# Kernel tuning notes

Hardware: AMD Instinct MI355X
Metric: run time of the kernel (lower is better)

Reference implementation:

```python
"""Hybrid bidirectional encoder trunk, DEPTH layers.

Every layer (macaron):
  x = x + 1/2 * SwiGLU_1(RMSNorm(x))
  x = x + Mixer_l(RMSNorm(x))
  x = x + 1/2 * SwiGLU_2(RMSNorm(x))
Even layers: Mixer = W_out[ shortconv_A || GQA_B ] from one combined input projection.
  A: B * conv3( C * h ) (centred depthwise width-3 conv over positions).
  B: grouped-query attention, per-head RMS-normalised q/k, 2-D axial rotary
     (row = t // GRID_W, col = t % GRID_W), bidirectional, 128-query blocks.
Odd layers: Mixer = W_out[ pool_C || sgu_D ] from one combined input projection.
  C: four channel groups, centred window mean (radius 1,2,4,8) minus token,
     cumulative-sum form, per-group linear map, per-channel scale.
  D: gMLP spatial gating in 128-position chunks: u * (W_s norm(v) + b).
Final RMSNorm.
Input x: (BATCH, SEQ, D_MODEL) float32. Output: (BATCH, SEQ, D_MODEL).
"""
import jax, jax.numpy as jnp
from jax import lax


D_MODEL = 1024
BATCH = 16
SEQ = 2048
DEPTH = 4

GRID_W = 64
HEAD_DIM = 64
N_Q_HEADS = 8
N_KV_HEADS = 2
Q_PER_KV = N_Q_HEADS // N_KV_HEADS
ATTN_WIDTH = N_Q_HEADS * HEAD_DIM
KV_WIDTH = N_KV_HEADS * HEAD_DIM
ROPE_THETA = 10000.0
Q_BLOCK = 128
CONV_WIDTH = D_MODEL // 2
POOL_WINDOWS = (2, 4, 8, 16)
N_POOL_GROUPS = 4
POOL_WIDTH = D_MODEL // 2
POOL_GROUP = POOL_WIDTH // N_POOL_GROUPS
SGU_WIDTH = D_MODEL // 2
N_SGU_GROUPS = 4
SGU_GROUP = SGU_WIDTH // N_SGU_GROUPS
SGU_CHUNK = 128
D_FF = 2816
EPS = 1e-6
EVEN_IN = 3 * CONV_WIDTH + ATTN_WIDTH + 2 * KV_WIDTH
EVEN_SPLITS = (CONV_WIDTH, 2 * CONV_WIDTH, 3 * CONV_WIDTH,
               3 * CONV_WIDTH + ATTN_WIDTH, 3 * CONV_WIDTH + ATTN_WIDTH + KV_WIDTH)
EVEN_MIX = CONV_WIDTH + ATTN_WIDTH
ODD_IN = POOL_WIDTH + 2 * SGU_WIDTH
ODD_SPLITS = (POOL_WIDTH, POOL_WIDTH + SGU_WIDTH)
ODD_MIX = POOL_WIDTH + SGU_WIDTH


def rms_norm(x, g):
    xf = x.astype(jnp.float32)
    y = xf * lax.rsqrt(jnp.mean(xf * xf, axis=-1, keepdims=True) + EPS)
    return (y * g.astype(jnp.float32)).astype(x.dtype)


def swiglu(x, w_in, w_out):
    g, u = jnp.split(x @ w_in, 2, axis=-1)
    return (jax.nn.silu(g) * u) @ w_out


def axial_rope_tables(seq):
    rows = seq // GRID_W
    r_idx, c_idx = jnp.meshgrid(jnp.arange(rows), jnp.arange(GRID_W), indexing='ij')
    r_idx = r_idx.reshape(-1).astype(jnp.float32)
    c_idx = c_idx.reshape(-1).astype(jnp.float32)
    n_freq = HEAD_DIM // 4
    inv = ROPE_THETA ** (-jnp.arange(n_freq, dtype=jnp.float32) / n_freq)
    ang = jnp.concatenate([r_idx[:, None] * inv, c_idx[:, None] * inv], axis=-1)
    return jnp.cos(ang), jnp.sin(ang)


def apply_rope(x, cos, sin):
    b, s, h, d = x.shape
    xf = x.astype(jnp.float32).reshape(b, s, h, d // 2, 2)
    x0, x1 = xf[..., 0], xf[..., 1]
    c = cos[None, :, None, :]
    sn = sin[None, :, None, :]
    out = jnp.stack([x0 * c - x1 * sn, x0 * sn + x1 * c], axis=-1)
    return out.reshape(b, s, h, d).astype(x.dtype)


def blocked_gqa(q, k, v):
    b, s, _, _ = q.shape
    nblk = s // Q_BLOCK
    qb = q.reshape(b, nblk, Q_BLOCK, N_KV_HEADS, Q_PER_KV, HEAD_DIM).transpose(1, 0, 2, 3, 4, 5)
    scale = HEAD_DIM ** -0.5

    def one_block(qi):
        sc = jnp.einsum('bqkgd,bskd->bkgqs', qi, k).astype(jnp.float32) * scale
        p = jax.nn.softmax(sc, axis=-1).astype(v.dtype)
        return jnp.einsum('bkgqs,bskd->bqkgd', p, v)

    o = lax.map(one_block, qb)
    return o.transpose(1, 0, 2, 3, 4, 5).reshape(b, s, ATTN_WIDTH)


def short_conv(h, w):
    hp = jnp.pad(h, ((0, 0), (1, 1), (0, 0)))
    return hp[:, :-2] * w[0] + hp[:, 1:-1] * w[1] + hp[:, 2:] * w[2]


def even_mixer(h, w_in, conv_w, q_g, k_g, w_out, cos, sin):
    b, s, _ = h.shape
    gate_b, gate_c, hc, q, k, v = jnp.split(h @ w_in, list(EVEN_SPLITS), axis=-1)
    a_out = gate_b * short_conv(gate_c * hc, conv_w)
    q = apply_rope(rms_norm(q.reshape(b, s, N_Q_HEADS, HEAD_DIM), q_g), cos, sin)
    k = apply_rope(rms_norm(k.reshape(b, s, N_KV_HEADS, HEAD_DIM), k_g), cos, sin)
    v = v.reshape(b, s, N_KV_HEADS, HEAD_DIM)
    b_out = blocked_gqa(q, k, v)
    return jnp.concatenate([a_out, b_out], axis=-1) @ w_out


def multiscale_pool(p):
    b, s, _ = p.shape
    pf = p.astype(jnp.float32)
    cs = jnp.concatenate([jnp.zeros((b, 1, POOL_WIDTH), jnp.float32), jnp.cumsum(pf, axis=1)], axis=1)
    t = jnp.arange(s)
    outs = []
    for gi, w in enumerate(POOL_WINDOWS):
        r = w // 2
        lo = jnp.maximum(t - r, 0)
        hi = jnp.minimum(t + r, s - 1)
        sl = slice(gi * POOL_GROUP, (gi + 1) * POOL_GROUP)
        csg = cs[:, :, sl]
        win = csg[:, hi + 1] - csg[:, lo]
        cnt = (hi - lo + 1).astype(jnp.float32)[None, :, None]
        outs.append(win / cnt - pf[:, :, sl])
    return jnp.concatenate(outs, axis=-1).astype(p.dtype)


def chunked_sgu(u, v, norm_g, w_s, b_s):
    b, s, _ = u.shape
    v = rms_norm(v, norm_g)
    n = s // SGU_CHUNK
    vc = v.reshape(b, n, SGU_CHUNK, N_SGU_GROUPS, SGU_GROUP)
    mixed = jnp.einsum('gpq,bnqgc->bnpgc', w_s, vc) + b_s.T[None, None, :, :, None]
    return u * mixed.reshape(b, s, SGU_WIDTH)


def odd_mixer(h, w_in, pool_w, pool_scale, sgu_norm, sgu_w, sgu_b, w_out):
    b, s, _ = h.shape
    p, u, v = jnp.split(h @ w_in, list(ODD_SPLITS), axis=-1)
    pooled = multiscale_pool(p).reshape(b, s, N_POOL_GROUPS, POOL_GROUP)
    c_out = jnp.einsum('bsgc,gcd->bsgd', pooled, pool_w).reshape(b, s, POOL_WIDTH) * pool_scale
    d_out = chunked_sgu(jax.nn.gelu(u), jax.nn.gelu(v), sgu_norm, sgu_w, sgu_b)
    return jnp.concatenate([c_out, d_out], axis=-1) @ w_out


def setup_inputs(seed: int = 0) -> dict:
    key = jax.random.key(seed)
    ks = jax.random.split(key, 24)
    n_even = (DEPTH + 1) // 2
    n_odd = DEPTH // 2
    f32 = jnp.float32

    def nrm(k, shape, scale):
        return jax.random.normal(k, shape, f32) * scale

    def gain(k, shape):
        return 1.0 + 0.02 * jax.random.normal(k, shape, f32)

    return {
        'x': jax.random.normal(ks[0], (BATCH, SEQ, D_MODEL), f32),
        'ffn1_norm': gain(ks[1], (DEPTH, D_MODEL)),
        'ffn1_w_in': nrm(ks[2], (DEPTH, D_MODEL, 2 * D_FF), D_MODEL ** -0.5),
        'ffn1_w_out': nrm(ks[3], (DEPTH, D_FF, D_MODEL), D_FF ** -0.5),
        'mix_norm': gain(ks[4], (DEPTH, D_MODEL)),
        'ffn2_norm': gain(ks[5], (DEPTH, D_MODEL)),
        'ffn2_w_in': nrm(ks[6], (DEPTH, D_MODEL, 2 * D_FF), D_MODEL ** -0.5),
        'ffn2_w_out': nrm(ks[7], (DEPTH, D_FF, D_MODEL), D_FF ** -0.5),
        'ev_w_in': nrm(ks[8], (n_even, D_MODEL, EVEN_IN), D_MODEL ** -0.5),
        'ev_conv_w': nrm(ks[9], (n_even, 3, CONV_WIDTH), 3 ** -0.5),
        'ev_q_norm': gain(ks[10], (n_even, HEAD_DIM)),
        'ev_k_norm': gain(ks[11], (n_even, HEAD_DIM)),
        'ev_w_out': nrm(ks[12], (n_even, EVEN_MIX, D_MODEL), EVEN_MIX ** -0.5),
        'od_w_in': nrm(ks[13], (n_odd, D_MODEL, ODD_IN), D_MODEL ** -0.5),
        'od_pool_w': nrm(ks[14], (n_odd, N_POOL_GROUPS, POOL_GROUP, POOL_GROUP), POOL_GROUP ** -0.5),
        'od_pool_scale': 1.0 + 0.1 * jax.random.normal(ks[15], (n_odd, POOL_WIDTH), f32),
        'od_sgu_norm': gain(ks[16], (n_odd, SGU_WIDTH)),
        'od_sgu_w': nrm(ks[17], (n_odd, N_SGU_GROUPS, SGU_CHUNK, SGU_CHUNK), SGU_CHUNK ** -0.5),
        'od_sgu_b': 1.0 + 0.01 * jax.random.normal(ks[18], (n_odd, N_SGU_GROUPS, SGU_CHUNK), f32),
        'od_w_out': nrm(ks[19], (n_odd, ODD_MIX, D_MODEL), ODD_MIX ** -0.5),
        'final_norm': gain(ks[20], (D_MODEL,)),
    }


def reference(x, ffn1_norm, ffn1_w_in, ffn1_w_out, mix_norm, ffn2_norm, ffn2_w_in, ffn2_w_out,
              ev_w_in, ev_conv_w, ev_q_norm, ev_k_norm, ev_w_out,
              od_w_in, od_pool_w, od_pool_scale, od_sgu_norm, od_sgu_w, od_sgu_b, od_w_out,
              final_norm):
    s = x.shape[1]
    cos, sin = axial_rope_tables(s)
    for layer in range(DEPTH):
        x = x + 0.5 * swiglu(rms_norm(x, ffn1_norm[layer]), ffn1_w_in[layer], ffn1_w_out[layer])
        h = rms_norm(x, mix_norm[layer])
        j = layer // 2
        if layer % 2 == 0:
            x = x + even_mixer(h, ev_w_in[j], ev_conv_w[j], ev_q_norm[j], ev_k_norm[j], ev_w_out[j], cos, sin)
        else:
            x = x + odd_mixer(h, od_w_in[j], od_pool_w[j], od_pool_scale[j], od_sgu_norm[j],
                              od_sgu_w[j], od_sgu_b[j], od_w_out[j])
        x = x + 0.5 * swiglu(rms_norm(x, ffn2_norm[layer]), ffn2_w_in[layer], ffn2_w_out[layer])
    return rms_norm(x, final_norm)
```

## Files before the change

kernel.hip:

```cpp
#include <hip/hip_runtime.h>
#include <hip/hip_cooperative_groups.h>
#include <hip/hip_bf16.h>
#include <cstdio>
#include <cstdint>
#include <cmath>
namespace pg8 {
#define PG8_LAS __attribute__((address_space(3)))
typedef unsigned short bf16_t;
typedef short bf16x8 __attribute__((ext_vector_type(8)));
typedef float f32x4 __attribute__((ext_vector_type(4)));
typedef unsigned u32x4 __attribute__((ext_vector_type(4)));
constexpr int BM = 256, BK = 64, HALF = 128, HTB = HALF * BK * 2  , STAGE_BYTES = 8 * HTB, NXCD = 8, WGM = 8;

__host__ __device__ __forceinline__ int lds_byte(int r, int c) { const int st = (r >> 4) * 2 + (c >> 5), rr = r & 15, cc = c & 31, ob = rr * 64 + cc * 2; return st * 1024 + (ob ^ (((ob >> 9) & 1) << 5)); }
__host__ __device__ __forceinline__ void stage_rc(int b, int& R, int& C) { const int st = b / 1024, sb = b % 1024, swz = sb ^ (((sb >> 9) & 1) << 5); R = (st >> 1) * 16 + swz / 64; C = (st & 1) * 32 + (swz % 64) / 2; }
__host__ __device__ __forceinline__ int perm32(int rho) { const int n = rho >> 4, i = rho & 15; return 8 * (i >> 2) + 4 * n + (i & 3); }

struct Unit { int pm, pn; };
struct Gemm { const bf16_t* A; const bf16_t* Bt; int M, N, K; };

struct StaticOrder {
    int nM, nN, nwg, G, c;
    __host__ __device__ void init(int M, int N, int G_, int c_) { nM = M / BM; nN = N / BM; nwg = nM * nN; G = G_; c = c_; }
    __host__ __device__ bool next(int i, Unit& u) const {
        const long L = (long)i * G + c; if (L >= nwg) return false;
        int wgid = (int)L; { const int q = nwg / NXCD, r = nwg % NXCD, xcd = wgid % NXCD, off = wgid / NXCD; wgid = (xcd < r ? xcd * (q + 1) : r * (q + 1) + (xcd - r) * q) + off; }
        const int nig = WGM * nN, gid = wgid / nig, fm = gid * WGM, gsz = (nM - fm) < WGM ? (nM - fm) : WGM;
        u.pm = fm + ((wgid % nig) % gsz); u.pn = (wgid % nig) / gsz; return true;
    }
    __device__ __forceinline__ void a_ready(const Unit&) const {}
    __device__ __forceinline__ void done(const Unit&) const {}
};
__device__ __forceinline__ unsigned cvt_pk_bf16(float lo, float hi) { unsigned r; asm volatile("v_cvt_pk_bf16_f32 %0, %1, %2" : "=v"(r) : "v"(lo), "v"(hi)); return r; }
typedef float f32x2 __attribute__((ext_vector_type(2)));
__device__ __forceinline__ float row_rs(const float* ssq, int row) { const f32x4 p = *(const f32x4*)(ssq + 4 * (size_t)row); return __builtin_amdgcn_rsqf(((p[0] + p[1]) + (p[2] + p[3])) * (1.0f / 1024.0f) + 1e-6f); }
__device__ __forceinline__ float silu_f(float g) { return g * __builtin_amdgcn_rcpf(1.0f + __builtin_amdgcn_exp2f(-1.4426950408889634f * g)); }
struct EpiSwiGLU {
    static constexpr bool PERM = true, AFTER_DRAIN = false;
    bf16_t* O; int ldc; const float* ssq;
    __device__ __forceinline__ void operator()(const f32x4 (&acc)[2][2][4][2], const Unit& u, int wr, int wc, int fr, int fq) const {
        const int row0 = u.pm * BM + wr * 64 + fr, col0 = u.pn * HALF + wc * 32 + 8 * fq;
#pragma unroll
        for (int ai = 0; ai < 2; ++ai)
#pragma unroll
            for (int m = 0; m < 4; ++m) { const int row = row0 + ai * HALF + m * 16; const float rs = row_rs(ssq, row);
                const f32x4 g0 = acc[ai][0][m][0] * rs, g1 = acc[ai][0][m][1] * rs, u0 = acc[ai][1][m][0] * rs, u1 = acc[ai][1][m][1] * rs;
                u32x4 w; w.x = cvt_pk_bf16(silu_f(g0[0]) * u0[0], silu_f(g0[1]) * u0[1]); w.y = cvt_pk_bf16(silu_f(g0[2]) * u0[2], silu_f(g0[3]) * u0[3]);
                w.z = cvt_pk_bf16(silu_f(g1[0]) * u1[0], silu_f(g1[1]) * u1[1]); w.w = cvt_pk_bf16(silu_f(g1[2]) * u1[2], silu_f(g1[3]) * u1[3]);
                *(u32x4*)(O + (size_t)row * ldc + col0) = w; }
    }
};
struct EpiRowScale {
    static constexpr bool PERM = true, AFTER_DRAIN = false;
    bf16_t* O; int ldc; const float* ssq;
    __device__ __forceinline__ void operator()(const f32x4 (&acc)[2][2][4][2], const Unit& u, int wr, int wc, int fr, int fq) const {
        const int row0 = u.pm * BM + wr * 64 + fr, col0 = u.pn * BM + wc * 32 + 8 * fq;
#pragma unroll
        for (int ai = 0; ai < 2; ++ai)
#pragma unroll
            for (int m = 0; m < 4; ++m) { const int row = row0 + ai * HALF + m * 16; const float rs = row_rs(ssq, row); bf16_t* rowp = O + (size_t)row * ldc + col0;
#pragma unroll
                for (int bj = 0; bj < 2; ++bj) { const f32x4 v0 = acc[ai][bj][m][0] * rs, v1 = acc[ai][bj][m][1] * rs;
                    u32x4 w; w.x = cvt_pk_bf16(v0[0], v0[1]); w.y = cvt_pk_bf16(v0[2], v0[3]); w.z = cvt_pk_bf16(v1[0], v1[1]); w.w = cvt_pk_bf16(v1[2], v1[3]);
                    *(u32x4*)(rowp + bj * HALF) = w; } }
    }
};
struct EpiResid {
    static constexpr bool PERM = true, AFTER_DRAIN = false;
    bf16_t* xb; float* ssq_out; float alpha;
    __device__ __forceinline__ void operator()(const f32x4 (&acc)[2][2][4][2], const Unit& u, int wr, int wc, int fr, int fq) const {
        PG8_LAS float* P = (PG8_LAS float*)(STAGE_BYTES);
        const int row0 = u.pm * BM + wr * 64 + fr, col0 = u.pn * BM + wc * 32 + 8 * fq;
#pragma unroll
        for (int ai = 0; ai < 2; ++ai)
#pragma unroll
            for (int m = 0; m < 4; ++m) { const int row = row0 + ai * HALF + m * 16; bf16_t* rowp = xb + (size_t)row * 1024 + col0; float s = 0.f;
#pragma unroll
                for (int bj = 0; bj < 2; ++bj) { const u32x4 b = *(const u32x4*)(rowp + bj * HALF);
                    const f32x4 b0 = {__builtin_bit_cast(float, b.x << 16), __builtin_bit_cast(float, b.x & 0xffff0000u), __builtin_bit_cast(float, b.y << 16), __builtin_bit_cast(float, b.y & 0xffff0000u)};
                    const f32x4 b1 = {__builtin_bit_cast(float, b.z << 16), __builtin_bit_cast(float, b.z & 0xffff0000u), __builtin_bit_cast(float, b.w << 16), __builtin_bit_cast(float, b.w & 0xffff0000u)};
                    const f32x4 o0 = b0 + acc[ai][bj][m][0] * alpha, o1 = b1 + acc[ai][bj][m][1] * alpha;
                    s += ((o0[0] * o0[0] + o0[1] * o0[1]) + (o0[2] * o0[2] + o0[3] * o0[3])) + ((o1[0] * o1[0] + o1[1] * o1[1]) + (o1[2] * o1[2] + o1[3] * o1[3]));
                    u32x4 w; w.x = cvt_pk_bf16(o0[0], o0[1]); w.y = cvt_pk_bf16(o0[2], o0[3]); w.z = cvt_pk_bf16(o1[0], o1[1]); w.w = cvt_pk_bf16(o1[2], o1[3]);
                    *(u32x4*)(rowp + bj * HALF) = w; }
                s += __shfl_xor(s, 16); s += __shfl_xor(s, 32);
                if (fq == 0) P[(ai * HALF + wr * 64 + m * 16 + fr) * 4 + wc] = s;
                if (m & 1) asm volatile("" ::: "memory"); }
        asm volatile("s_waitcnt lgkmcnt(0)" ::: "memory"); __builtin_amdgcn_s_barrier(); asm volatile("" ::: "memory");
        int t = threadIdx.x; asm volatile("" : "+v"(t));
        if (t < 256) { const f32x4 p = *(const PG8_LAS f32x4*)(P + 4 * t); ssq_out[(size_t)(u.pm * BM + t) * 4 + u.pn] = (p[0] + p[1]) + (p[2] + p[3]); }
    }
};

template <class Epi, class Sched, bool ALIGN_EPI = false, bool SP2 = false>
__device__ __forceinline__ void gemm_phase(PG8_LAS unsigned char* lds, const Gemm g, const Sched& S, const Epi& E) {
    int tid_ = threadIdx.x; asm volatile("" : "+v"(tid_));
    const int tid = tid_, wid = __builtin_amdgcn_readfirstlane(tid >> 6), lane = tid & 63, wr = wid >> 2, wc = wid & 3, fr = lane & 15, fq = lane >> 4;
    const int K = g.K, nt = K / BK;
    unsigned voffA[2], voffB[2];
#pragma unroll
    for (int i = 0; i < 2; ++i) { int R, C; stage_rc(tid * 16 + i * 8192, R, C); const int Rb = Epi::PERM ? ((R & ~31) + perm32(R & 31)) : R;
        voffA[i] = (unsigned)(R * K + C) * 2u; voffB[i] = (unsigned)(Rb * K + C) * 2u; }
    const size_t kstep = (size_t)(BK * 2);
    const size_t hstep = (size_t)HALF * K * 2;
    const size_t tstep = 2 * hstep;
    const unsigned ldsw = (unsigned)wid * 1024u;
    const int aoff = lds_byte(wr * 64 + fr, fq * 8), boff = lds_byte(wc * 32 + fr, fq * 8);
#define PG8_SA(b, h) (((b) * 2 + (h)) * HTB)
#define PG8_SB(b, h) ((4 + (b) * 2 + (h)) * HTB)
#define PG8_STAGE(bufoff, gbase, voff) do { _Pragma("unroll") for (int _i = 0; _i < 2; ++_i) \
        __builtin_amdgcn_global_load_lds((const unsigned*)((const char*)(gbase) + (voff)[_i]), (PG8_LAS unsigned*)(lds + (bufoff) + ldsw + _i * 8192), 16, 0, 0); } while (0)
#define PG8_LDA(dst, b, h) do { _Pragma("unroll") for (int m = 0; m < 4; ++m) _Pragma("unroll") for (int k = 0; k < 2; ++k) dst[m][k] = *(const PG8_LAS bf16x8*)(lds + PG8_SA(b, h) + aoff + m * 2048 + k * 1024); } while (0)
#define PG8_LDB(dst, b, h) do { _Pragma("unroll") for (int n = 0; n < 2; ++n) _Pragma("unroll") for (int k = 0; k < 2; ++k) dst[n][k] = *(const PG8_LAS bf16x8*)(lds + PG8_SB(b, h) + boff + n * 2048 + k * 1024); } while (0)
#define PG8_MMA(ai, bj, At, Bt) do { __builtin_amdgcn_s_setprio(1); _Pragma("unroll") for (int m = 0; m < 4; ++m) _Pragma("unroll") for (int n = 0; n < 2; ++n) _Pragma("unroll") for (int k = 0; k < 2; ++k) \
        acc[ai][bj][m][n] = __builtin_amdgcn_mfma_f32_16x16x32_bf16(Bt[n][k], At[m][k], acc[ai][bj][m][n], 0, 0, 0); __builtin_amdgcn_s_setprio(0); } while (0)
#define PG8_WAIT_V(n) asm volatile("s_waitcnt vmcnt(" #n ")" ::: "memory")
#define PG8_WAIT_L(n) asm volatile("s_waitcnt lgkmcnt(" #n ")" ::: "memory")
#define PG8_BAR __builtin_amdgcn_s_barrier()
#define PG8_SCHED __builtin_amdgcn_sched_barrier(0)
    Unit cur, nxt; int ui = 0;
    if (!S.next(0, cur)) return;
    f32x4 acc[2][2][4][2];
#pragma unroll
    for (int a = 0; a < 2; ++a)
#pragma unroll
        for (int b = 0; b < 2; ++b)
#pragma unroll
            for (int m = 0; m < 4; ++m)
#pragma unroll
                for (int n = 0; n < 2; ++n) acc[a][b][m][n] = (f32x4){0.f, 0.f, 0.f, 0.f};
    bf16x8 At[4][2], B0[2][2], B1[2][2];
    const char* cA = (const char*)g.A + (size_t)cur.pm * tstep; const char* cB = (const char*)g.Bt + (size_t)cur.pn * tstep;
    S.a_ready(cur);
    if constexpr (SP2) {
        PG8_STAGE(PG8_SB(0, 0), cB, voffB); PG8_STAGE(PG8_SB(0, 1), cB + hstep, voffB); PG8_STAGE(PG8_SA(0, 0), cA, voffA); PG8_STAGE(PG8_SA(0, 1), cA + hstep, voffA);
        if (wr == 1) PG8_BAR;
        PG8_WAIT_V(2); PG8_BAR;
        PG8_STAGE(PG8_SB(1, 0), cB + kstep, voffB); PG8_STAGE(PG8_SA(1, 0), cA + kstep, voffA); PG8_STAGE(PG8_SB(1, 1), cB + hstep + kstep, voffB);
        PG8_WAIT_V(6); PG8_BAR;
    } else {
        PG8_STAGE(PG8_SB(0, 0), cB, voffB); PG8_STAGE(PG8_SA(0, 0), cA, voffA); PG8_STAGE(PG8_SB(0, 1), cB + hstep, voffB); PG8_STAGE(PG8_SA(0, 1), cA + hstep, voffA);
        if (wr == 1) PG8_BAR;
        PG8_WAIT_V(4); PG8_BAR;
        PG8_STAGE(PG8_SB(1, 0), cB + kstep, voffB); PG8_STAGE(PG8_SA(1, 0), cA + kstep, voffA); PG8_STAGE(PG8_SB(1, 1), cB + hstep + kstep, voffB);
        PG8_WAIT_V(6); PG8_BAR;
    }
    for (;;) {
        const bool has_next = S.next(ui + 1, nxt);
        const char* nA = has_next ? (const char*)g.A + (size_t)nxt.pm * tstep : cA; const char* nB = has_next ? (const char*)g.Bt + (size_t)nxt.pn * tstep : cB;
        for (int t = 0; t < nt; t += 2) {
            const bool last = (t == nt - 2);
            const char* a1 = cA + (size_t)(t + 1) * kstep;
            const char* a2 = last ? nA : cA + (size_t)(t + 2) * kstep; const char* b2 = last ? nB : cB + (size_t)(t + 2) * kstep;
            const char* a3 = a2 + kstep; const char* b3 = b2 + kstep;
            if (last && has_next) S.a_ready(nxt);
            if constexpr (SP2) {
            PG8_LDB(B0, 0, 0); PG8_LDB(B1, 0, 1); PG8_SCHED; PG8_LDA(At, 0, 0); PG8_STAGE(PG8_SA(1, 1), a1 + hstep, voffA);
            PG8_WAIT_V(8); PG8_WAIT_L(0); PG8_BAR; PG8_MMA(0, 0, At, B0); PG8_MMA(0, 1, At, B1); PG8_BAR; PG8_SCHED;
            PG8_LDA(At, 0, 1); PG8_STAGE(PG8_SB(0, 0), b2, voffB); PG8_STAGE(PG8_SB(0, 1), b2 + hstep, voffB); PG8_STAGE(PG8_SA(0, 0), a2, voffA);
            PG8_WAIT_V(8); PG8_WAIT_L(0); PG8_BAR; PG8_MMA(1, 0, At, B0); PG8_MMA(1, 1, At, B1); PG8_BAR; PG8_SCHED;
            PG8_LDB(B0, 1, 0); PG8_LDB(B1, 1, 1); PG8_SCHED; PG8_LDA(At, 1, 0); PG8_STAGE(PG8_SA(0, 1), a2 + hstep, voffA);
            PG8_WAIT_V(8); PG8_WAIT_L(0); PG8_BAR; PG8_MMA(0, 0, At, B0); PG8_MMA(0, 1, At, B1); PG8_BAR; PG8_SCHED;
            PG8_LDA(At, 1, 1); PG8_STAGE(PG8_SB(1, 0), b3, voffB); PG8_STAGE(PG8_SB(1, 1), b3 + hstep, voffB); PG8_STAGE(PG8_SA(1, 0), a3, voffA);
            PG8_WAIT_V(8); PG8_WAIT_L(0); PG8_BAR; PG8_MMA(1, 0, At, B0); PG8_MMA(1, 1, At, B1); PG8_BAR; PG8_SCHED;
            } else {
            PG8_LDB(B0, 0, 0); PG8_SCHED; PG8_LDA(At, 0, 0); PG8_STAGE(PG8_SA(1, 1), a1 + hstep, voffA);
            PG8_WAIT_L(8); PG8_BAR; PG8_WAIT_L(0); PG8_MMA(0, 0, At, B0); PG8_BAR; PG8_SCHED;
            PG8_LDB(B1, 0, 1); PG8_STAGE(PG8_SB(0, 0), b2, voffB);
            PG8_BAR; PG8_WAIT_L(0); PG8_MMA(0, 1, At, B1); PG8_BAR;
            PG8_LDA(At, 0, 1); PG8_STAGE(PG8_SA(0, 0), a2, voffA);
            PG8_BAR; PG8_WAIT_L(0); PG8_MMA(1, 0, At, B0); PG8_BAR; PG8_SCHED;
            PG8_STAGE(PG8_SB(0, 1), b2 + hstep, voffB);
            PG8_WAIT_V(6); PG8_BAR; PG8_MMA(1, 1, At, B1); PG8_BAR;
            PG8_LDB(B0, 1, 0); PG8_SCHED; PG8_LDA(At, 1, 0); PG8_STAGE(PG8_SA(0, 1), a2 + hstep, voffA);
            PG8_WAIT_L(8); PG8_BAR; PG8_WAIT_L(0); PG8_MMA(0, 0, At, B0); PG8_BAR; PG8_SCHED;
            PG8_LDB(B1, 1, 1); PG8_STAGE(PG8_SB(1, 0), b3, voffB);
            PG8_BAR; PG8_WAIT_L(0); PG8_MMA(0, 1, At, B1); PG8_BAR;
            PG8_LDA(At, 1, 1); PG8_STAGE(PG8_SA(1, 0), a3, voffA);
            PG8_BAR; PG8_WAIT_L(0); PG8_MMA(1, 0, At, B0); PG8_BAR; PG8_SCHED;
            PG8_STAGE(PG8_SB(1, 1), b3 + hstep, voffB);
            PG8_WAIT_V(6); PG8_BAR; PG8_MMA(1, 1, At, B1); PG8_BAR;
            }
        }
        if constexpr (ALIGN_EPI) { if (wr == 0) PG8_BAR; }
        if constexpr (!Epi::AFTER_DRAIN) { E(acc, cur, wr, wc, fr, fq); S.done(cur); }
        if (!has_next) break;
#pragma unroll
        for (int a = 0; a < 2; ++a)
#pragma unroll
            for (int b = 0; b < 2; ++b)
#pragma unroll
                for (int m = 0; m < 4; ++m)
#pragma unroll
                    for (int n = 0; n < 2; ++n) acc[a][b][m][n] = (f32x4){0.f, 0.f, 0.f, 0.f};
        cur = nxt; cA = nA; cB = nB; ++ui;
        if constexpr (ALIGN_EPI) { if (wr == 1) PG8_BAR; }
    }
    PG8_WAIT_V(0);
    if constexpr (!ALIGN_EPI) { if (wr == 0) PG8_BAR; }
    PG8_BAR;
    if constexpr (Epi::AFTER_DRAIN) { E.fused(acc, cur, wr, wc, fr, fq, lds, wid, lane); S.done(cur); }
#undef PG8_SA
#undef PG8_SB
#undef PG8_STAGE
#undef PG8_LDA
#undef PG8_LDB
#undef PG8_MMA
#undef PG8_WAIT_V
#undef PG8_WAIT_L
#undef PG8_BAR
#undef PG8_SCHED
}
}
namespace attn_body {
using bf16=__hip_bfloat16;
using bf16x8=__attribute__((ext_vector_type(8)))short;
using s16x4=__attribute__((ext_vector_type(4)))short;
using f32x16=__attribute__((ext_vector_type(16)))float;
using u32x4=__attribute__((ext_vector_type(4)))unsigned;
constexpr int BATCH=16,NHEAD=8,SEQ=2048,D=64,PQ=2304,PO=1024;
constexpr int NW=8,QBLK=32,QB=QBLK*NW,KVBLK=64,NQB=SEQ/QB;
constexpr int ATTN_UNIT_ROWS=QB;
__device__ __forceinline__ int crow(int r,int hi){return (r&3)+8*(r>>2)+4*hi;}
#define SBAR() __builtin_amdgcn_sched_barrier(0)
__device__ __forceinline__ void cmask(f32x16&p0,f32x16&p1,int jb,int qrel,int hi){
  const float NEG=-INFINITY; int kb=64*jb+4*hi;
  #pragma unroll
  for(int r=0;r<16;++r){int kv=kb+(r&3)+8*(r>>2); if(kv>qrel)p0[r]=NEG; if(kv+32>qrel)p1[r]=NEG;}
}

constexpr int NSLOT=3, SLOTB=8192;
constexpr int LDS_K=0, LDS_V=NSLOT*SLOTB, LDS_WS=2*NSLOT*SLOTB, LDS_OST=LDS_WS+NW*64*4, LDS_BYTES=LDS_OST+NW*4096;
constexpr float C2=0.125f*1.4426950408889634f;
__device__ __forceinline__ void glds16(const void*gsrc,unsigned lds_dst){unsigned keep;
  asm volatile("s_mov_b32 %0, m0\n\ts_mov_b32 m0, %2\n\ts_nop 0\n\tglobal_load_lds_dwordx4 %1, off\n\ts_mov_b32 m0, %0":"=&s"(keep):"v"(gsrc),"s"(lds_dst):"memory");}
__device__ __forceinline__ float max3f(float a,float b,float c){float r;asm("v_max3_f32 %0, %1, %2, %3":"=v"(r):"v"(a),"v"(b),"v"(c));return r;}
__device__ __forceinline__ float max2f(float a,float b){float r;asm("v_max_f32_e32 %0, %1, %2":"=v"(r):"v"(a),"v"(b));return r;}
__device__ __forceinline__ float fadd_s(float a,float b){float r;asm("v_add_f32_e32 %0, %1, %2":"=v"(r):"v"(a),"v"(b));return r;}
__device__ __forceinline__ float fsub_s(float a,float b){float r;asm("v_sub_f32_e32 %0, %1, %2":"=v"(r):"v"(a),"v"(b));return r;}
typedef float f32x2_t __attribute__((ext_vector_type(2))); typedef __bf16 bf16x2_t __attribute__((ext_vector_type(2)));
__device__ __forceinline__ unsigned cvtpk_s(float lo,float hi){f32x2_t v={lo,hi};bf16x2_t b=__builtin_convertvector(v,bf16x2_t);return __builtin_bit_cast(unsigned,b);}
#define WAIT_BAR(N) asm volatile("s_waitcnt vmcnt(" #N ") lgkmcnt(0)\n\ts_barrier":::"memory")

__device__ __forceinline__ void qkt(f32x16&p0,f32x16&p1,const char*Kslot,const bf16x8*qr,const f32x16&negm,int r32,int hi){
  const char*kb=Kslot+hi*1024+r32*16;
  #pragma unroll
  for(int d0=0;d0<4;++d0){
    const bf16x8 b0=*reinterpret_cast<const bf16x8*>(kb+d0*2048);
    const bf16x8 b1=*reinterpret_cast<const bf16x8*>(kb+d0*2048+512);
    if(d0==0){p0=__builtin_amdgcn_mfma_f32_32x32x16_bf16(b0,qr[0],negm,0,0,0);p1=__builtin_amdgcn_mfma_f32_32x32x16_bf16(b1,qr[0],negm,0,0,0);}
    else{p0=__builtin_amdgcn_mfma_f32_32x32x16_bf16(b0,qr[d0],p0,0,0,0);p1=__builtin_amdgcn_mfma_f32_32x32x16_bf16(b1,qr[d0],p1,0,0,0);}}
}
typedef __attribute__((address_space(3))) const char* lds_cptr;
typedef short v4i16_t __attribute__((ext_vector_type(4)));
__device__ __forceinline__ void kload8(bf16x8*kf,lds_cptr kp){
  kf[0]=*(const __attribute__((address_space(3))) bf16x8*)(kp);      kf[1]=*(const __attribute__((address_space(3))) bf16x8*)(kp+512);
  kf[2]=*(const __attribute__((address_space(3))) bf16x8*)(kp+2048); kf[3]=*(const __attribute__((address_space(3))) bf16x8*)(kp+2560);
  kf[4]=*(const __attribute__((address_space(3))) bf16x8*)(kp+4096); kf[5]=*(const __attribute__((address_space(3))) bf16x8*)(kp+4608);
  kf[6]=*(const __attribute__((address_space(3))) bf16x8*)(kp+6144); kf[7]=*(const __attribute__((address_space(3))) bf16x8*)(kp+6656);
}
__device__ __forceinline__ void kload2(bf16x8*kf,lds_cptr kp,int j){ kf[2*j]=*(const __attribute__((address_space(3))) bf16x8*)(kp+j*2048); kf[2*j+1]=*(const __attribute__((address_space(3))) bf16x8*)(kp+j*2048+512); }
__device__ __forceinline__ s16x4 vtr(lds_cptr p){ return __builtin_bit_cast(s16x4,__builtin_amdgcn_ds_read_tr16_b64_v4i16((__attribute__((address_space(3))) v4i16_t*)p)); }
__device__ __forceinline__ float rowmax(const f32x16&p0,const f32x16&p1){
  float a=max3f(p0[0],p0[1],p1[0]),b=max3f(p0[2],p0[3],p1[1]);a=max3f(a,p1[2],p1[3]);
  #pragma unroll
  for(int r=4;r<16;r+=4){a=max3f(a,p0[r],p0[r+1]);b=max3f(b,p0[r+2],p0[r+3]);a=max3f(a,p1[r],p1[r+1]);b=max3f(b,p1[r+2],p1[r+3]);}
  const float m=max2f(a,b);
  auto rr=__builtin_amdgcn_permlane32_swap(__float_as_uint(m),__float_as_uint(m),false,false);
  return max2f(__uint_as_float(rr[0]),__uint_as_float(rr[1]));
}
__device__ __forceinline__ void pv(f32x16*o,int vb,bf16x8 pa0,bf16x8 pa1,bf16x8 pa2,bf16x8 pa3){
  #pragma unroll
  for(int d0=0;d0<2;++d0){s16x4 lo[4],hi[4];
    #pragma unroll
    for(int ks=0;ks<4;++ks){
      asm volatile("ds_read_b64_tr_b16 %0,%1 offset:%c2":"=&v"(lo[ks]):"v"(vb),"i"(d0*4096+ks*1024):"memory");
      asm volatile("ds_read_b64_tr_b16 %0,%1 offset:%c2":"=&v"(hi[ks]):"v"(vb),"i"(d0*4096+ks*1024+512):"memory");}
    asm volatile("s_waitcnt lgkmcnt(0)":::"memory");SBAR();
    #define PK(k) (bf16x8){lo[k][0],lo[k][1],lo[k][2],lo[k][3],hi[k][0],hi[k][1],hi[k][2],hi[k][3]}
    o[d0]=__builtin_amdgcn_mfma_f32_32x32x16_bf16(pa0,PK(0),o[d0],0,0,0);
    o[d0]=__builtin_amdgcn_mfma_f32_32x32x16_bf16(pa1,PK(1),o[d0],0,0,0);
    o[d0]=__builtin_amdgcn_mfma_f32_32x32x16_bf16(pa2,PK(2),o[d0],0,0,0);
    o[d0]=__builtin_amdgcn_mfma_f32_32x32x16_bf16(pa3,PK(3),o[d0],0,0,0);
    #undef PK
  }
}

#ifndef ATTN_STORE16
#define ATTN_STORE16(p,v) (*(u32x4*)(p)=(v))
#endif
template<int THRL> __device__ __forceinline__ void attn_unit(int b,int qb,const bf16*Q,const bf16*__restrict__ K,const bf16*__restrict__ V,bf16*O,char*shm){
  int tid_=threadIdx.x; asm volatile("":"+v"(tid_)); const int tid=tid_,lane=tid&63,r32=lane&31,hi=lane>>5; const int wid=__builtin_amdgcn_readfirstlane(tid>>6);
  const long rowbase=(long)b*SEQ; const int q0=qb*QB;
  const bf16*Qw=Q+(rowbase+q0+wid*QBLK)*PQ;
  const bf16*Kh=K+rowbase*PQ,*Vh=V+rowbase*PQ;
  const unsigned lds0=(unsigned)(uintptr_t)shm;
  float*wsf=(float*)(shm+LDS_WS)+wid*64;
  const bf16*ksrc=Kh+(long)lane*PQ+wid*8;
  const bf16*vsrc=Vh+(long)(16*(wid&3)+(lane>>2))*PQ+(wid>>2)*32+(lane&3)*8;
  const unsigned kdst=lds0+LDS_K+wid*1024, vdst=lds0+LDS_V+wid*1024;
  #define DMA_K(t,slot) glds16(ksrc+(long)(t)*KVBLK*PQ,(unsigned)__builtin_amdgcn_readfirstlane(kdst+(slot)))
  #define DMA_V(t,slot) glds16(vsrc+(long)(t)*KVBLK*PQ,(unsigned)__builtin_amdgcn_readfirstlane(vdst+(slot)))
  const int vb0=(int)(lds0+LDS_V)+((lane>>4)&1)*32+(lane&3)*8+(4*hi+((lane&15)>>2))*64;
  const char*Kbase=shm+LDS_K; bf16x8 kf[8];
  const lds_cptr shm3=(lds_cptr)shm; const lds_cptr kp0=shm3+LDS_K+hi*1024+r32*16; const lds_cptr vp0=shm3+LDS_V+((lane>>4)&1)*32+(lane&3)*8+(4*hi+((lane&15)>>2))*64;
  int NT=SEQ/KVBLK; asm volatile("":"+s"(NT));
  DMA_K(0,0);DMA_V(0,0);DMA_K(1,SLOTB);
  bf16x8 qr[4];
  #pragma unroll
  for(int d0=0;d0<4;++d0)qr[d0]=*reinterpret_cast<const bf16x8*>(&Qw[(long)r32*PQ+d0*16+hi*8]);
  float mhat=0.f,l_reg=0.f;f32x16 o[2];o[0]=f32x16{};o[1]=f32x16{};f32x16 negm=f32x16{};asm volatile("":"+v"(negm));
    #define CMASK(P0,P1,t) do{}while(0)
  bool resc=false;
  #define START(P0,P1) do{ const float rm=rowmax(P0,P1); resc=false; \
    { const float dl=rm; mhat=fadd_s(mhat,dl); \
      _Pragma("unroll") for(int r=0;r<16;++r){P0[r]=fsub_s(P0[r],dl);P1[r]=fsub_s(P1[r],dl);} \
      _Pragma("unroll") for(int r=0;r<16;++r)negm[r]=-mhat; asm volatile("":"+v"(negm)); } \
    _Pragma("unroll") for(int r=0;r<16;++r)P0[r]=__builtin_amdgcn_exp2f(P0[r]); }while(0)
  #define RESC() do{ if(resc){ asm volatile("s_waitcnt lgkmcnt(0)":::"memory"); \
      _Pragma("unroll") for(int d_=0;d_<2;++d_) _Pragma("unroll") for(int r=0;r<16;++r)o[d_][r]*=wsf[crow(r,hi)]; } }while(0)
  f32x16 pA0,pA1,pB0,pB1;
  int sl_prev=0,sl_cur=0,sl_next=SLOTB;
  #define ROT() do{sl_prev=sl_cur;sl_cur=sl_next;sl_next=(sl_next==(NSLOT-1)*SLOTB)?0:sl_next+SLOTB;}while(0)
  DMA_K(2,2*SLOTB);
  WAIT_BAR(3);
  qkt(pA0,pA1,Kbase,qr,negm,r32,hi);asm volatile("s_nop 15\n\ts_nop 7":"+v"(pA0),"+v"(pA1));CMASK(pA0,pA1,0);
  START(pA0,pA1);
  _Pragma("unroll") for(int r=0;r<16;++r)pA1[r]=__builtin_amdgcn_exp2f(pA1[r]);
  WAIT_BAR(0);
  DMA_K(3,0);DMA_V(1,SLOTB);
  ROT();
  kload8(kf,kp0+sl_cur);
  WAIT_BAR(2);
  s16x4 vlo[8],vhi[8]; u32x4 pw0,pw1,pw2,pw3;
  #define PKW(P,B) cvtpk_s(P[B],P[B+1])
  #define PAF(k) __builtin_bit_cast(bf16x8,pw##k)
  #define VFR(i) (bf16x8){vlo[i][0],vlo[i][1],vlo[i][2],vlo[i][3],vhi[i][0],vhi[i][1],vhi[i][2],vhi[i][3]}
  #define PIN(x) asm volatile("":"+v"(x))
  #define MX3(a,b,c) __builtin_fmaxf(__builtin_fmaxf((a),(b)),(c))
  #define GAPA(MF,A0,A1,A2,A3,W0,W1,PW) do{ MF; sacc+=A0; sacc+=A1; sacc+=A2; sacc+=A3; PIN(sacc); W0; W1; PIN(PW); SBAR(); }while(0)
  #define EX(v) __builtin_amdgcn_exp2f(v)
  #define GAPB(MF,X,B) do{ MF; X[B]=EX(X[B]); X[B+1]=EX(X[B+1]); X[B+2]=EX(X[B+2]); X[B+3]=EX(X[B+3]); PIN(X); SBAR(); }while(0)
  #define VRD(i) do{ vlo[i]=vtr(vp_+(((i)>>2)*4096+((i)&3)*1024)); vhi[i]=vtr(vp_+(((i)>>2)*4096+((i)&3)*1024+512)); }while(0)
  #define KRD(G,j) do{ if(G){ kload2(kf,kp0+sl_next,j); SBAR(); } }while(0)
  #define STEP(C0,C1,P0,P1,t,GK,GV,GL) do{ SBAR(); \
    const lds_cptr vp_=vp0+sl_prev; \
    VRD(0); SBAR(); float sacc=(P0[0]+P0[1]); \
    GAPA(C0=__builtin_amdgcn_mfma_f32_32x32x16_bf16(kf[0],qr[0],negm,0,0,0), P0[2],P0[3],P0[4],P0[5],     pw0[0]=PKW(P0,0), pw0[1]=PKW(P0,2), pw0); \
    VRD(4); SBAR(); GAPA(C1=__builtin_amdgcn_mfma_f32_32x32x16_bf16(kf[1],qr[0],negm,0,0,0), P0[6],P0[7],P0[8],P0[9],     pw0[2]=PKW(P0,4), pw0[3]=PKW(P0,6), pw0); \
    VRD(1); SBAR(); GAPA(C0=__builtin_amdgcn_mfma_f32_32x32x16_bf16(kf[2],qr[1],C0,0,0,0),   P0[10],P0[11],P0[12],P0[13], pw1[0]=PKW(P0,8), pw1[1]=PKW(P0,10), pw1); \
    VRD(5); SBAR(); GAPA(C1=__builtin_amdgcn_mfma_f32_32x32x16_bf16(kf[3],qr[1],C1,0,0,0),   P0[14],P0[15],P1[0],P1[1],   pw1[2]=PKW(P0,12),pw1[3]=PKW(P0,14), pw1); \
    VRD(2); SBAR(); GAPA(C0=__builtin_amdgcn_mfma_f32_32x32x16_bf16(kf[4],qr[2],C0,0,0,0),   P1[2],P1[3],P1[4],P1[5],     pw2[0]=PKW(P1,0), pw2[1]=PKW(P1,2), pw2); \
    VRD(6); SBAR(); GAPA(C1=__builtin_amdgcn_mfma_f32_32x32x16_bf16(kf[5],qr[2],C1,0,0,0),   P1[6],P1[7],P1[8],P1[9],     pw2[2]=PKW(P1,4), pw2[3]=PKW(P1,6), pw2); \
    VRD(3); SBAR(); GAPA(C0=__builtin_amdgcn_mfma_f32_32x32x16_bf16(kf[6],qr[3],C0,0,0,0),   P1[10],P1[11],P1[12],P1[13], pw3[0]=PKW(P1,8), pw3[1]=PKW(P1,10), pw3); \
    VRD(7); SBAR(); GAPA(C1=__builtin_amdgcn_mfma_f32_32x32x16_bf16(kf[7],qr[3],C1,0,0,0),   P1[14],P1[15],0.f,0.f,       pw3[2]=PKW(P1,12),pw3[3]=PKW(P1,14), pw3); \
    l_reg+=sacc; \
    if(GK){DMA_K((t)+3,sl_cur);} if(GV){DMA_V((t)+1,sl_next);} \
    CMASK(C0,C1,t); \
    { float a=MX3(C0[0],C0[1],C1[0]),b=MX3(C0[2],C0[3],C1[1]); a=MX3(a,C1[2],C1[3]); \
      _Pragma("unroll") for(int r=4;r<16;r+=4){a=MX3(a,C0[r],C0[r+1]);b=MX3(b,C0[r+2],C0[r+3]);a=MX3(a,C1[r],C1[r+1]);b=MX3(b,C1[r+2],C1[r+3]);} \
      float rm=__builtin_fmaxf(a,b); { auto rr=__builtin_amdgcn_permlane32_swap(__float_as_uint(rm),__float_as_uint(rm),false,false); rm=__builtin_fmaxf(__uint_as_float(rr[0]),__uint_as_float(rr[1])); } \
      resc=false; \
      if(__builtin_expect(__any(rm>(float)THRL),0)){ const float dl=__builtin_fmaxf(rm,0.f); mhat+=dl; \
        _Pragma("unroll") for(int r=0;r<16;++r){C0[r]-=dl;C1[r]-=dl;} \
        _Pragma("unroll") for(int r=0;r<16;++r)negm[r]=-mhat; asm volatile("":"+v"(negm)); \
        const float f=__builtin_amdgcn_exp2f(-dl); l_reg*=f; if(hi==0)wsf[r32]=f; resc=true; } } \
    SBAR(); \
    GAPB(o[0]=__builtin_amdgcn_mfma_f32_32x32x16_bf16(PAF(0),VFR(0),o[0],0,0,0), C0,0); \
    GAPB(o[1]=__builtin_amdgcn_mfma_f32_32x32x16_bf16(PAF(0),VFR(4),o[1],0,0,0), C0,4); \
    KRD(GL,0); GAPB(o[0]=__builtin_amdgcn_mfma_f32_32x32x16_bf16(PAF(1),VFR(1),o[0],0,0,0), C0,8); \
    KRD(GL,1); GAPB(o[1]=__builtin_amdgcn_mfma_f32_32x32x16_bf16(PAF(1),VFR(5),o[1],0,0,0), C0,12); \
    KRD(GL,2); GAPB(o[0]=__builtin_amdgcn_mfma_f32_32x32x16_bf16(PAF(2),VFR(2),o[0],0,0,0), C1,0); \
    KRD(GL,3); GAPB(o[1]=__builtin_amdgcn_mfma_f32_32x32x16_bf16(PAF(2),VFR(6),o[1],0,0,0), C1,4); \
    GAPB(o[0]=__builtin_amdgcn_mfma_f32_32x32x16_bf16(PAF(3),VFR(3),o[0],0,0,0), C1,8); \
    GAPB(o[1]=__builtin_amdgcn_mfma_f32_32x32x16_bf16(PAF(3),VFR(7),o[1],0,0,0), C1,12); \
    }while(0)
  int t=1;
  #undef CMASK
  #define CMASK(P0,P1,t) do{}while(0)
  for(;t+5<NT;t+=2){
    STEP(pB0,pB1,pA0,pA1,t,true,true,true);     WAIT_BAR(2); RESC(); ROT();
    STEP(pA0,pA1,pB0,pB1,t+1,true,true,true);   WAIT_BAR(2); RESC(); ROT();
  }
  #undef CMASK
  #define CMASK(P0,P1,t) do{}while(0)
  #define ENDW(tt) do{ if((tt)+3<NT){WAIT_BAR(2);} else if((tt)+2<NT){WAIT_BAR(1);} else {WAIT_BAR(0);} }while(0)
  for(;t+1<NT;t+=2){
    STEP(pB0,pB1,pA0,pA1,t,(t+3<NT),(t+1<NT),(t+1<NT));       ENDW(t);   RESC(); ROT();
    STEP(pA0,pA1,pB0,pB1,t+1,(t+4<NT),(t+2<NT),(t+2<NT));     ENDW(t+1); RESC(); ROT();
  }
  STEP(pB0,pB1,pA0,pA1,NT-1,false,false,false); RESC();
  { float sacc=pB0[0]+pB0[1]; _Pragma("unroll") for(int r=2;r<16;++r)sacc+=pB0[r]; _Pragma("unroll") for(int r=0;r<16;++r)sacc+=pB1[r]; l_reg+=sacc;
    pw0=(u32x4){PKW(pB0,0),PKW(pB0,2),PKW(pB0,4),PKW(pB0,6)};pw1=(u32x4){PKW(pB0,8),PKW(pB0,10),PKW(pB0,12),PKW(pB0,14)};pw2=(u32x4){PKW(pB1,0),PKW(pB1,2),PKW(pB1,4),PKW(pB1,6)};pw3=(u32x4){PKW(pB1,8),PKW(pB1,10),PKW(pB1,12),PKW(pB1,14)};
    SBAR(); pv(o,vb0+sl_cur,PAF(0),PAF(1),PAF(2),PAF(3)); }
  #undef PKW
  #undef PAF
  #undef VFR
  #undef PIN
  #undef MX3
  #undef GAPA
  #undef GAPB
  #undef EX
  #undef VRD
  #undef KRD
  #undef STEP
  #undef ENDW
  {auto rr=__builtin_amdgcn_permlane32_swap(__float_as_uint(l_reg),__float_as_uint(l_reg),false,false);l_reg=__uint_as_float(rr[0])+__uint_as_float(rr[1]);}
  if(hi==0)wsf[32+r32]=l_reg;asm volatile("s_waitcnt lgkmcnt(0)":::"memory");
  float rli[16];
  #pragma unroll
  for(int r=0;r<16;++r)rli[r]=__builtin_amdgcn_rcpf(wsf[32+crow(r,hi)]);
  bf16*Ow=O+(rowbase+q0+wid*QBLK)*PO;
  { bf16*stg=(bf16*)(shm+LDS_OST)+wid*2048;
    #pragma unroll
    for(int r=0;r<16;++r){const int orow=crow(r,hi);
      #pragma unroll
      for(int d0=0;d0<2;++d0)stg[orow*64+d0*32+r32]=__float2bfloat16(o[d0][r]*rli[r]);}
    asm volatile("s_waitcnt lgkmcnt(0)":::"memory");
    #pragma unroll
    for(int i=0;i<4;++i){const int row=i*8+(lane>>3),ch=lane&7; const u32x4 v=*(const u32x4*)(stg+row*64+ch*8); ATTN_STORE16(Ow+(long)row*PO+ch*8,v);} }
  asm volatile("s_waitcnt lgkmcnt(0)\n\ts_barrier":::"memory");
  #undef DMA_K
  #undef DMA_V
  #undef CMASK
  #undef START
  #undef RESC
  #undef ROT
}
constexpr int ATTN_LDS_BYTES=LDS_BYTES;
#undef SBAR
#undef WAIT_BAR
}
namespace cg = cooperative_groups;
constexpr int NWAVES = 8;
constexpr int M = 32768, DMODEL = 1024, DFF = 2816, SEQ = 2048, EV_IN = 2304, OD_IN = 1536;
constexpr float EPS = 1e-6f;
constexpr size_t MiB = 1u << 20;
constexpr size_t WS_SSQ = 432 * MiB;
constexpr size_t WS_SGUW = 2 * MiB;
constexpr size_t WS_W1T = 4 * MiB;
constexpr size_t WS_W2T = 92 * MiB;
constexpr size_t WS_EVIN = 136 * MiB;
constexpr size_t WS_EVOUT = 145 * MiB;
constexpr size_t WS_ODIN = 149 * MiB;
constexpr size_t WS_ODOUT = 155 * MiB;
constexpr size_t WS_XB = 160 * MiB;
constexpr size_t WS_ACT = 224 * MiB;
constexpr size_t WS_PROJ = 224 * MiB;
constexpr size_t WS_MIX = 368 * MiB;
constexpr size_t WS_BAR = 440 * MiB, BAR_BYTES = 16384;
constexpr size_t WS_END = 441 * MiB;
constexpr int RING_BYTES = 131072, PTAB_BYTES = 4096, MISC_OFF = RING_BYTES + PTAB_BYTES, LDS_BYTES = 147456;

#define GAS __attribute__((address_space(1)))
#define LAS __attribute__((address_space(3)))
typedef unsigned short bf16;
typedef unsigned v4u __attribute__((ext_vector_type(4)));
typedef unsigned v2u __attribute__((ext_vector_type(2)));
typedef float f32x4 __attribute__((ext_vector_type(4)));
typedef short bf16x8 __attribute__((ext_vector_type(8)));
#define LDS_WAIT() asm volatile("s_waitcnt lgkmcnt(0)" ::: "memory")
__device__ __forceinline__ unsigned f2bf(float f) { unsigned u = __builtin_bit_cast(unsigned, f); return (u + 0x7fffu + ((u >> 16) & 1u)) >> 16; }
__device__ __forceinline__ unsigned pk2(float lo, float hi) { return pg8::cvt_pk_bf16(lo, hi); }
__device__ __forceinline__ float bflo(unsigned u) { return __builtin_bit_cast(float, u << 16); }
__device__ __forceinline__ float bfhi(unsigned u) { return __builtin_bit_cast(float, u & 0xffff0000u); }
#define UNPACK8(X_, W_) do { X_[0] = bflo(W_[0]); X_[1] = bfhi(W_[0]); X_[2] = bflo(W_[1]); X_[3] = bfhi(W_[1]); X_[4] = bflo(W_[2]); X_[5] = bfhi(W_[2]); X_[6] = bflo(W_[3]); X_[7] = bfhi(W_[3]); } while (0)
__device__ __forceinline__ float gelu_tanh(float x) {
    const float z2 = 1.5957691216057308f * (x + 0.044715f * x * x * x);
    return x * __builtin_amdgcn_rcpf(1.0f + __builtin_amdgcn_exp2f(-1.4426950408889634f * z2));
}
__device__ __forceinline__ float wave_sum(float v) {
#pragma unroll
    for (int o = 1; o < 64; o <<= 1) v += __shfl_xor(v, o);
    return v;
}

struct Args { const float* in[21]; float* out; unsigned char* ws; };
#define XB_TMO      128
#define XB_XCNT(j)  (256  + 64 * (j))
#define XB_XSUB(j)  (1280 + 64 * (j))
#define XB_XGEN(j)  (2304 + 64 * (j))
#define XB_TOP      3328
#define XB_TOPGEN   3392
#define XCD_BAR_WORDS 3456
#define XB_SPIN_CAP (1u << 18)

__device__ __forceinline__ unsigned xb_ld(unsigned* p)              { return __hip_atomic_load(p, __ATOMIC_RELAXED, __HIP_MEMORY_SCOPE_AGENT); }
__device__ __forceinline__ unsigned xb_add(unsigned* p, unsigned v) { return __hip_atomic_fetch_add(p, v, __ATOMIC_RELAXED, __HIP_MEMORY_SCOPE_AGENT); }
__device__ __forceinline__ unsigned xb_xcc_id() { return (unsigned)__builtin_amdgcn_s_getreg((3 << 11) | 20) & 0xFu; }
#define XB_SPIN(cond, bar) do { unsigned _sp = 0; while (cond) { __builtin_amdgcn_s_sleep(1); \
    if ((++_sp & 255u) == 0u) { if (xb_ld(&(bar)[XB_TMO])) break; if (_sp > XB_SPIN_CAP) { atomicAdd(&(bar)[XB_TMO], 1u); break; } } } } while (0)

struct XcdBarrier {
    unsigned* bar; unsigned x;
    volatile LAS unsigned* st;
};

__device__ __forceinline__ XcdBarrier xcd_barrier_post(unsigned* bar, volatile LAS unsigned* st) {
    XcdBarrier b; b.bar = bar; b.x = xb_xcc_id(); b.st = st;
    if (threadIdx.x == 0) (void)xb_add(&bar[XB_XCNT(b.x)], 1u);
    return b;
}
__device__ __forceinline__ void xcd_barrier_complete(unsigned* bar, unsigned x, unsigned& nloc, unsigned& nx) {
    const unsigned G = gridDim.x * gridDim.y * gridDim.z;
    unsigned sum, cnt, mine, sp = 0u;
    for (;;) {
        sum = 0u; cnt = 0u; mine = 0u;
#pragma unroll
        for (unsigned j = 0; j < 16; ++j) { const unsigned c = xb_ld(&bar[XB_XCNT(j)]); sum += c; cnt += (c > 0u) ? 1u : 0u; mine = (j == x) ? c : mine; }
        if (sum == G) break;
        __builtin_amdgcn_s_sleep(1);
        if ((++sp & 255u) == 0u) { if (xb_ld(&bar[XB_TMO])) break; if (sp > XB_SPIN_CAP) { atomicAdd(&bar[XB_TMO], 1u); break; } }
    }
    nloc = mine > 0u ? mine : 1u; nx = cnt > 0u ? cnt : 1u;
}

__device__ __forceinline__ void xcd_barrier(const XcdBarrier& b) {
    asm volatile("s_waitcnt vmcnt(0)" ::: "memory");
    __syncthreads();
    if (threadIdx.x == 0) {
        unsigned* bar = b.bar;
        __builtin_amdgcn_s_waitcnt(0);
        unsigned nloc = b.st[0], nx = b.st[1];
        if (nloc == 0u) { xcd_barrier_complete(bar, b.x, nloc, nx); b.st[0] = nloc; b.st[1] = nx; }
        const unsigned old = xb_add(&bar[XB_XSUB(b.x)], 1u);
        const unsigned gen = old / nloc;
        if (old + 1u == (gen + 1u) * nloc) {
            __builtin_amdgcn_fence(__ATOMIC_RELEASE, "agent");
            asm volatile("s_waitcnt vmcnt(0)" ::: "memory");
            const unsigned og = xb_add(&bar[XB_TOP], 1u);
            const unsigned tg = og / nx;
            if (og + 1u == (tg + 1u) * nx) xb_add(&bar[XB_TOPGEN], 1u);
            else XB_SPIN(xb_ld(&bar[XB_TOPGEN]) == tg, bar);
            __builtin_amdgcn_fence(__ATOMIC_ACQUIRE, "agent");
            xb_add(&bar[XB_XGEN(b.x)], 1u);
            asm volatile("s_waitcnt vmcnt(0)" ::: "memory");
        } else {
            XB_SPIN(xb_ld(&bar[XB_XGEN(b.x)]) == gen, bar);
            __builtin_amdgcn_fence(__ATOMIC_ACQUIRE, "agent");
            asm volatile("s_waitcnt vmcnt(0)" ::: "memory");
        }
    }
    __syncthreads();
}


enum { I_X = 0, I_F1N, I_F1WI, I_F1WO, I_MIXN, I_F2N, I_F2WI, I_F2WO, I_EVWI, I_EVCONV, I_EVQN, I_EVKN, I_EVWO, I_ODWI, I_ODPW, I_ODPS, I_ODSN, I_ODSW, I_ODSB, I_ODWO, I_FINN };

__device__ __forceinline__ void tr_item(const float* W, int ldw, const float* gain, bf16* WT, int dstK, int koff, int k0, int n0, int drow, LAS float* scr, int lane) {
#pragma unroll 16
    for (int i = 0; i < 32; ++i) { const int kk = 2 * i + (lane >> 5); float w = W[(size_t)(k0 + kk) * ldw + n0 + (lane & 31)]; if (gain) w *= gain[k0 + kk]; scr[kk * 33 + (lane & 31)] = w; }
    LDS_WAIT(); asm volatile("" ::: "memory");
    const int c = lane & 7;
#pragma unroll
    for (int j = 0; j < 4; ++j) { const int n = (lane >> 3) + 8 * j; const LAS float* s = scr + (8 * c) * 33 + n;
        v4u o; o.x = pk2(s[0 * 33], s[1 * 33]); o.y = pk2(s[2 * 33], s[3 * 33]); o.z = pk2(s[4 * 33], s[5 * 33]); o.w = pk2(s[6 * 33], s[7 * 33]);
        *(GAS v4u*)(WT + (size_t)(drow + n) * dstK + koff + k0 + 8 * c) = o; }
    LDS_WAIT(); asm volatile("" ::: "memory");
}

__device__ __forceinline__ void p0_prologue(const Args& a, LAS unsigned char* lds, int gw, int NGW, int gtid, int GT, int wave, int lane) {
    unsigned char* ws = a.ws;
    LAS float* scr = (LAS float*)(lds + wave * 16384);
    constexpr int N_W1 = 8 * 2816, N_W2 = 8 * 1408, N_EI = 2 * 1152, N_EO = 2 * 512, N_OI = 2 * 768, N_OO = 2 * 256, NITEMS = N_W1 + N_W2 + N_EI + N_EO + N_OI + N_OO;
    for (int it = gw; it < NITEMS; it += NGW) {
        int r = it; const float* W; const float* gain = nullptr; bf16* WT; int ldw, dstK, koff = 0, nblk, mode = 0;
        if (r < N_W1) { const int m = r / 2816; r -= m * 2816; const int l = m & 3, f2 = m >> 2; W = a.in[f2 ? I_F2WI : I_F1WI] + (size_t)l * 1024 * 5632; gain = a.in[f2 ? I_F2N : I_F1N] + l * 1024;
            WT = (bf16*)(ws + WS_W1T) + (size_t)m * 5632 * 1024; ldw = 5632; dstK = 1024; nblk = 176; mode = 1; }
        else if ((r -= N_W1) < N_W2) { const int m = r / 1408; r -= m * 1408; const int l = m & 3, f2 = m >> 2; W = a.in[f2 ? I_F2WO : I_F1WO] + (size_t)l * 2816 * 1024;
            WT = (bf16*)(ws + WS_W2T) + (size_t)m * 1024 * 2816; ldw = 1024; dstK = 2816; nblk = 32; }
        else if ((r -= N_W2) < N_EI) { const int j = r / 1152; r -= j * 1152; W = a.in[I_EVWI] + (size_t)j * 1024 * 2304; gain = a.in[I_MIXN] + (2 * j) * 1024;
            WT = (bf16*)(ws + WS_EVIN) + (size_t)j * 2304 * 1024; ldw = 2304; dstK = 1024; nblk = 72; }
        else if ((r -= N_EI) < N_EO) { const int j = r / 512; r -= j * 512; W = a.in[I_EVWO] + (size_t)j * 1024 * 1024;
            WT = (bf16*)(ws + WS_EVOUT) + (size_t)j * 1024 * 1024; ldw = 1024; dstK = 1024; nblk = 32; }
        else if ((r -= N_EO) < N_OI) { const int j = r / 768; r -= j * 768; W = a.in[I_ODWI] + (size_t)j * 1024 * 1536; gain = a.in[I_MIXN] + (2 * j + 1) * 1024;
            WT = (bf16*)(ws + WS_ODIN) + (size_t)j * 1536 * 1024; ldw = 1536; dstK = 1024; nblk = 48; }
        else { r -= N_OI; const int j = r / 256; r -= j * 256; W = a.in[I_ODWO] + (size_t)j * 1024 * 1024 + (size_t)512 * 1024;
            WT = (bf16*)(ws + WS_ODOUT) + (size_t)j * 1024 * 1024; ldw = 1024; dstK = 1024; koff = 512; nblk = 32; }
        const int kb = r / nblk, nb = r - kb * nblk, k0 = 64 * kb, n0 = 32 * nb;
        int drow = n0;
        if (mode == 1) { const int nn = n0 < 2816 ? n0 : n0 - 2816; drow = (nn >> 7) * 256 + (nn & 127) + (n0 < 2816 ? 0 : 128); }
        tr_item(W, ldw, gain, WT, dstK, koff, k0, n0, drow, scr, lane);
    }
    for (int it = gw; it < 2048; it += NGW) {
        const int j = it >> 10, g = (it >> 8) & 3, cb = (it >> 4) & 15, n = (it & 15) * 64 + lane;
        const float* pw = a.in[I_ODPW] + ((size_t)(j * 4 + g) * 128 + cb * 8) * 128; const float* sc = a.in[I_ODPS] + j * 512 + g * 128; const float* wo = a.in[I_ODWO] + (size_t)j * 1024 * 1024 + (size_t)(g * 128) * 1024 + n;
        float acc[8];
#pragma unroll
        for (int e = 0; e < 8; ++e) acc[e] = 0.f;
        for (int d0 = 0; d0 < 128; d0 += 16) { float wv[16];
#pragma unroll
            for (int d = 0; d < 16; ++d) wv[d] = wo[(size_t)(d0 + d) * 1024];
#pragma unroll
            for (int d = 0; d < 16; ++d) { const float w = wv[d] * sc[d0 + d];
#pragma unroll
                for (int e = 0; e < 8; ++e) acc[e] += pw[e * 128 + d0 + d] * w; } }
        v4u o; o.x = pk2(acc[0], acc[1]); o.y = pk2(acc[2], acc[3]); o.z = pk2(acc[4], acc[5]); o.w = pk2(acc[6], acc[7]);
        *(v4u*)((bf16*)(ws + WS_ODOUT) + (size_t)j * 1024 * 1024 + (size_t)n * 1024 + g * 128 + cb * 8) = o;
    }
    { const float* x = a.in[I_X]; bf16* xb = (bf16*)(ws + WS_XB); float* ssq0 = (float*)(ws + WS_SSQ);
      for (int m = gw; m < M; m += NGW) { const f32x4* xr = (const f32x4*)(x + (size_t)m * 1024) + lane; f32x4 v[4]; float s = 0.f;
#pragma unroll
          for (int j = 0; j < 4; ++j) { v[j] = xr[64 * j]; s += (v[j].x * v[j].x + v[j].y * v[j].y) + (v[j].z * v[j].z + v[j].w * v[j].w); }
          s = wave_sum(s); if (lane == 0) *(f32x4*)(ssq0 + 4 * (size_t)m) = (f32x4){s, 0.f, 0.f, 0.f};
          v2u* o8 = (v2u*)(xb + (size_t)m * 1024) + lane;
#pragma unroll
          for (int j = 0; j < 4; ++j) { v2u w; w.x = pk2(v[j].x, v[j].y); w.y = pk2(v[j].z, v[j].w); o8[64 * j] = w; } } }
    { const f32x4* s = (const f32x4*)a.in[I_ODSW]; v2u* o = (v2u*)(ws + WS_SGUW); for (int i = gtid; i < 2 * 4 * 128 * 128 / 4; i += GT) { const f32x4 v = s[i]; v2u w; w.x = pk2(v.x, v.y); w.y = pk2(v.z, v.w); o[i] = w; } }
}

__device__ __forceinline__ void even_prep(bf16* proj, bf16* mix, const float* qg, const float* kg, const float* convw, int gtid, int GT) {
    for (int it = gtid; it < M * 80; it += GT) {
        const int tok = it / 80, r = it - tok * 80, h = r >> 3, sub = r & 7;
        bf16* p = proj + (size_t)tok * EV_IN + 1536 + h * 64 + sub * 8;
        const v4u w = *(const v4u*)p; float x[8]; UNPACK8(x, w);
        float s = 0.f;
#pragma unroll
        for (int e = 0; e < 8; ++e) s += x[e] * x[e];
        s += __shfl_xor(s, 1); s += __shfl_xor(s, 2); s += __shfl_xor(s, 4);
        const float rs = __builtin_amdgcn_rsqf(s * (1.0f / 64.0f) + EPS);
        const float* gn = (h < 8 ? qg : kg) + sub * 8;
        const f32x4 g0 = *(const f32x4*)gn, g1 = *(const f32x4*)(gn + 4);
        const float gv[8] = {g0.x, g0.y, g0.z, g0.w, g1.x, g1.y, g1.z, g1.w};
        const int t = tok & (SEQ - 1); const float pos = (float)(sub < 4 ? (t >> 6) : (t & 63));
        const float osc = h < 8 ? attn_body::C2 : 1.0f;
        float o[8];
#pragma unroll
        for (int e = 0; e < 4; ++e) { const int j = (sub & 3) * 4 + e; const float inv = __builtin_amdgcn_exp2f(-(float)j * 0.83048202372184059f);
            const float ang = pos * inv, c = __cosf(ang), sn = __sinf(ang);
            const float x0 = x[2 * e] * rs * gv[2 * e], x1 = x[2 * e + 1] * rs * gv[2 * e + 1];
            o[2 * e] = (x0 * c - x1 * sn) * osc; o[2 * e + 1] = (x0 * sn + x1 * c) * osc; }
        v4u ow; ow.x = pk2(o[0], o[1]); ow.y = pk2(o[2], o[3]); ow.z = pk2(o[4], o[5]); ow.w = pk2(o[6], o[7]);
        *(v4u*)p = ow;
    }
    for (int it = gtid; it < M * 64; it += GT) {
        const int tok = it >> 6, c = (it & 63) * 8, t = tok & (SEQ - 1);
        const bf16* pr = proj + (size_t)tok * EV_IN + c;
        const v4u zero = (v4u){0u, 0u, 0u, 0u};
        const v4u wb = *(const v4u*)pr, wc1 = *(const v4u*)(pr + 512), wh1 = *(const v4u*)(pr + 1024);
        const v4u wc0 = t > 0 ? *(const v4u*)(pr - EV_IN + 512) : zero, wh0 = t > 0 ? *(const v4u*)(pr - EV_IN + 1024) : zero;
        const v4u wc2 = t < SEQ - 1 ? *(const v4u*)(pr + EV_IN + 512) : zero, wh2 = t < SEQ - 1 ? *(const v4u*)(pr + EV_IN + 1024) : zero;
        float gb[8], c0[8], h0[8], c1[8], h1[8], c2[8], h2[8];
        UNPACK8(gb, wb); UNPACK8(c0, wc0); UNPACK8(h0, wh0); UNPACK8(c1, wc1); UNPACK8(h1, wh1); UNPACK8(c2, wc2); UNPACK8(h2, wh2);
        const f32x4 a0 = *(const f32x4*)(convw + c), a1 = *(const f32x4*)(convw + c + 4), b0 = *(const f32x4*)(convw + 512 + c), b1 = *(const f32x4*)(convw + 512 + c + 4), d0 = *(const f32x4*)(convw + 1024 + c), d1 = *(const f32x4*)(convw + 1024 + c + 4);
        const float w0[8] = {a0.x, a0.y, a0.z, a0.w, a1.x, a1.y, a1.z, a1.w}, w1[8] = {b0.x, b0.y, b0.z, b0.w, b1.x, b1.y, b1.z, b1.w}, w2[8] = {d0.x, d0.y, d0.z, d0.w, d1.x, d1.y, d1.z, d1.w};
        float o[8];
#pragma unroll
        for (int e = 0; e < 8; ++e) o[e] = gb[e] * (w0[e] * (c0[e] * h0[e]) + w1[e] * (c1[e] * h1[e]) + w2[e] * (c2[e] * h2[e]));
        v4u ow; ow.x = pk2(o[0], o[1]); ow.y = pk2(o[2], o[3]); ow.z = pk2(o[4], o[5]); ow.w = pk2(o[6], o[7]);
        *(v4u*)(mix + (size_t)tok * 1024 + c) = ow;
    }
}

template <int R> __device__ __forceinline__ void pool_item(const bf16* pb, bf16* mp, int t) {
    v4u w[2 * R + 1];
#pragma unroll
    for (int d = 0; d <= 2 * R; ++d) { const int tt = t + d - R; w[d] = (tt >= 0 && tt < SEQ) ? *(const v4u*)(pb + (size_t)tt * OD_IN) : (v4u){0u, 0u, 0u, 0u}; }
    float acc[8];
#pragma unroll
    for (int e = 0; e < 8; ++e) acc[e] = 0.f;
#pragma unroll
    for (int d = 0; d <= 2 * R; ++d) { float x[8]; UNPACK8(x, w[d]);
#pragma unroll
        for (int e = 0; e < 8; ++e) acc[e] += x[e]; }
    const int lo = t - R < 0 ? 0 : t - R, hi = t + R > SEQ - 1 ? SEQ - 1 : t + R;
    const float inv = 1.0f / (float)(hi - lo + 1);
    float xs[8]; UNPACK8(xs, w[R]);
    v4u ow; ow.x = pk2(acc[0] * inv - xs[0], acc[1] * inv - xs[1]); ow.y = pk2(acc[2] * inv - xs[2], acc[3] * inv - xs[3]);
    ow.z = pk2(acc[4] * inv - xs[4], acc[5] * inv - xs[5]); ow.w = pk2(acc[6] * inv - xs[6], acc[7] * inv - xs[7]);
    *(v4u*)mp = ow;
}
__device__ __forceinline__ void odd_pool(const bf16* proj, bf16* mix, int gw, int NGW, int lane) {
    for (int wi = gw; wi < M; wi += NGW) {
        const int g = wi & 3, tok = (wi >> 2) * 4 + (lane >> 4), c = g * 128 + (lane & 15) * 8, t = tok & (SEQ - 1);
        const bf16* pb = proj + (size_t)(tok - t) * OD_IN + c; bf16* mp = mix + (size_t)tok * 1024 + c;
        if (g == 0) pool_item<1>(pb, mp, t); else if (g == 1) pool_item<2>(pb, mp, t); else if (g == 2) pool_item<4>(pb, mp, t); else pool_item<8>(pb, mp, t);
    }
}

__device__ __forceinline__ void sgu_chunk(int ch, const bf16* proj, const bf16* sguw, const float* norm_g, const float* b_s, bf16* mix, LAS unsigned char* lds, int tid, int lane, int wave) {
    LAS float* rstd = (LAS float*)lds;
    LAS unsigned short* vnT = (LAS unsigned short*)(lds + 512);
    const size_t row0 = (size_t)ch * 128;
    const int q = tid >> 2, part = tid & 3, fr = lane & 15, fq = lane >> 4;
    { const bf16* vp = proj + (row0 + q) * OD_IN + 1024 + part * 128; float s = 0.f;
#pragma unroll 4
      for (int i = 0; i < 16; ++i) { const v4u w = *(const v4u*)(vp + 8 * i); float x[8]; UNPACK8(x, w);
#pragma unroll
          for (int e = 0; e < 8; ++e) { const float gl = gelu_tanh(x[e]); s += gl * gl; } }
      s += __shfl_xor(s, 1); s += __shfl_xor(s, 2);
      if (part == 0) rstd[q] = __builtin_amdgcn_rsqf(s * (1.0f / 512.0f) + EPS); }
    __syncthreads();
    for (int g = 0; g < 4; ++g) {
        { const float rs = rstd[q]; const int cs = part * 32; const bf16* vp = proj + (row0 + q) * OD_IN + 1024 + g * 128 + cs; const float* ng = norm_g + g * 128 + cs;
#pragma unroll
          for (int i = 0; i < 4; ++i) { const v4u w = *(const v4u*)(vp + 8 * i); float x[8]; UNPACK8(x, w);
              const f32x4 n0 = *(const f32x4*)(ng + 8 * i), n1 = *(const f32x4*)(ng + 8 * i + 4); const float nv[8] = {n0.x, n0.y, n0.z, n0.w, n1.x, n1.y, n1.z, n1.w};
#pragma unroll
              for (int e = 0; e < 8; ++e) vnT[(cs + 8 * i + e) * 136 + q] = (unsigned short)f2bf(gelu_tanh(x[e]) * rs * nv[e]); } }
        __syncthreads();
        f32x4 acc[8];
#pragma unroll
        for (int n = 0; n < 8; ++n) acc[n] = (f32x4){0.f, 0.f, 0.f, 0.f};
        const int p = 16 * wave + fr;
#pragma unroll
        for (int ks = 0; ks < 4; ++ks) { const bf16x8 af = *(const bf16x8*)(sguw + ((size_t)(g * 128 + p) * 128 + 32 * ks + 8 * fq));
#pragma unroll
            for (int n = 0; n < 8; ++n) { const bf16x8 bfv = *(const LAS bf16x8*)(vnT + (16 * n + fr) * 136 + 32 * ks + 8 * fq);
                acc[n] = __builtin_amdgcn_mfma_f32_16x16x32_bf16(bfv, af, acc[n], 0, 0, 0); } }
        const float bias = b_s[g * 128 + p];
        const bf16* up = proj + (row0 + p) * OD_IN + 512 + g * 128 + 4 * fq; bf16* op = mix + (row0 + p) * 1024 + 512 + g * 128 + 4 * fq;
#pragma unroll
        for (int n = 0; n < 8; ++n) { const v2u uw = *(const v2u*)(up + 16 * n);
            v2u ow; ow.x = pk2(gelu_tanh(bflo(uw.x)) * (acc[n][0] + bias), gelu_tanh(bfhi(uw.x)) * (acc[n][1] + bias)); ow.y = pk2(gelu_tanh(bflo(uw.y)) * (acc[n][2] + bias), gelu_tanh(bfhi(uw.y)) * (acc[n][3] + bias));
            *(v2u*)(op + 16 * n) = ow; }
        __syncthreads();
    }
}

struct Ctx { int tid, lane, wave, G, bx, vcu, gw, NGW, gtid, GT; };
__device__ __forceinline__ Ctx mkctx() {
    Ctx c; int t = threadIdx.x; asm volatile("" : "+v"(t)); int g = gridDim.x, b = blockIdx.x; asm volatile("" : "+s"(g), "+s"(b));
    c.tid = t; c.lane = t & 63; c.wave = __builtin_amdgcn_readfirstlane(t >> 6); c.G = g; c.bx = b;
    c.vcu = (g % 8 == 0) ? (b % 8) * (g / 8) + b / 8 : b;
    c.gw = c.vcu * NWAVES + c.wave; c.NGW = g * NWAVES; c.gtid = b * (NWAVES * 64) + t; c.GT = g * NWAVES * 64; return c;
}
__device__ __forceinline__ const Args* kargs() { auto p = __builtin_amdgcn_kernarg_segment_ptr(); asm volatile("" : "+s"(p)); return (const Args*)p; }
#define CG_SYNC() do { asm volatile("s_waitcnt vmcnt(0) lgkmcnt(0)" ::: "memory"); __syncthreads(); cg::this_grid().sync(); __builtin_amdgcn_fence(__ATOMIC_ACQUIRE, "agent"); asm volatile("s_waitcnt vmcnt(0)" ::: "memory"); } while (0)
#define GRID_SYNC() do { XcdBarrier b_; b_.bar = (unsigned*)(kargs()->ws + WS_BAR); b_.x = xb_xcc_id(); b_.st = (volatile LAS unsigned*)(lds + MISC_OFF); xcd_barrier(b_); } while (0)

__global__ void __launch_bounds__(NWAVES * 64, 2) mega_fwd(Args args_unused) {
    extern __shared__ __attribute__((aligned(16))) unsigned char lds_raw[];
    LAS unsigned char* lds = (LAS unsigned char*)lds_raw;
    if (threadIdx.x == 0) { ((volatile LAS unsigned*)(lds + MISC_OFF))[0] = 0u; ((volatile LAS unsigned*)(lds + MISC_OFF))[1] = 0u; }
    __syncthreads();
    (void)xcd_barrier_post((unsigned*)(kargs()->ws + WS_BAR), (volatile LAS unsigned*)(lds + MISC_OFF));
#ifndef DUP_P0
#define DUP_P0 0
#endif
    for (int rp = 0; rp <= DUP_P0; ++rp) { const Ctx c = mkctx(); const Args* A = kargs(); p0_prologue(*A, lds, c.gw, c.NGW, c.gtid, c.GT, c.wave, c.lane); }
    CG_SYNC();

    for (int j = 0; j < 12; ++j) {
        const int l = j / 3, kind = j - 3 * l;
        if (kind != 1) {
            const int wi = (kind == 2 ? 4 : 0) + l;
#ifndef DUP_G1
#define DUP_G1 0
#endif
            for (int rp = 0; rp <= DUP_G1; ++rp) { const Ctx c = mkctx(); const Args* A = kargs(); unsigned char* ws = A->ws;
              pg8::Gemm g{(const bf16*)(ws + WS_XB), (const bf16*)(ws + WS_W1T) + (size_t)wi * 5632 * 1024, M, 2 * DFF, DMODEL}; pg8::StaticOrder S; S.init(M, 2 * DFF, c.G, c.bx);
              pg8::EpiSwiGLU E{(bf16*)(ws + WS_ACT), DFF, (const float*)(ws + WS_SSQ) + (size_t)j * M * 4};
              pg8::gemm_phase<pg8::EpiSwiGLU, pg8::StaticOrder, true, true>(lds, g, S, E); }
            GRID_SYNC();
        } else {
            const int jj = l >> 1; const bool even = (l & 1) == 0;
#ifndef DUP_G3
#define DUP_G3 0
#endif
            for (int rp = 0; rp <= DUP_G3; ++rp) { const Ctx c = mkctx(); const Args* A = kargs(); unsigned char* ws = A->ws; const int N = even ? EV_IN : OD_IN;
              const bf16* wt = even ? (const bf16*)(ws + WS_EVIN) + (size_t)jj * EV_IN * 1024 : (const bf16*)(ws + WS_ODIN) + (size_t)jj * OD_IN * 1024;
              pg8::Gemm g{(const bf16*)(ws + WS_XB), wt, M, N, DMODEL}; pg8::StaticOrder S; S.init(M, N, c.G, c.bx);
              pg8::EpiRowScale E{(bf16*)(ws + WS_PROJ), N, (const float*)(ws + WS_SSQ) + (size_t)j * M * 4};
              pg8::gemm_phase<pg8::EpiRowScale, pg8::StaticOrder, true, true>(lds, g, S, E); }
            GRID_SYNC();
            if (even) {
                { const Ctx c = mkctx(); const Args* A = kargs(); unsigned char* ws = A->ws;
                  even_prep((bf16*)(ws + WS_PROJ), (bf16*)(ws + WS_MIX), A->in[I_EVQN] + jj * 64, A->in[I_EVKN] + jj * 64, A->in[I_EVCONV] + jj * 3 * 512, c.gtid, c.GT); }
                GRID_SYNC();
#ifndef DUP_ATTN
#define DUP_ATTN 0
#endif
                for (int rp = 0; rp <= DUP_ATTN; ++rp) { const Ctx c = mkctx(); const Args* A = kargs(); unsigned char* ws = A->ws; const attn_body::bf16* PROJ = (const attn_body::bf16*)(ws + WS_PROJ); attn_body::bf16* MIX = (attn_body::bf16*)(ws + WS_MIX);
                  for (int ui = c.vcu; ui < 1024; ui += c.G) {
                      const int bh = ui >> 3, qb = ui & 7, b = bh >> 3, h = bh & 7, kvh = h >> 2;
                      attn_body::attn_unit<8>(b, qb, PROJ + 1536 + h * 64, PROJ + 2048 + kvh * 64, PROJ + 2176 + kvh * 64, MIX + 512 + h * 64, (char*)lds_raw);
                  } }
            } else {
                { const Ctx c = mkctx(); const Args* A = kargs(); unsigned char* ws = A->ws; odd_pool((const bf16*)(ws + WS_PROJ), (bf16*)(ws + WS_MIX), c.gw, c.NGW, c.lane); }
#ifndef DUP_SGU
#define DUP_SGU 0
#endif
                for (int rp = 0; rp <= DUP_SGU; ++rp)
                { const Ctx c = mkctx(); const Args* A = kargs(); unsigned char* ws = A->ws;
                  for (int ch = c.vcu; ch < 256; ch += c.G)
                      sgu_chunk(ch, (const bf16*)(ws + WS_PROJ), (const bf16*)(ws + WS_SGUW) + (size_t)jj * 4 * 128 * 128, A->in[I_ODSN] + jj * 512, A->in[I_ODSB] + jj * 512, (bf16*)(ws + WS_MIX), lds, c.tid, c.lane, c.wave); }
            }
            GRID_SYNC();
        }
#ifndef DUP_G2
#define DUP_G2 0
#endif
        for (int rp = 0; rp <= DUP_G2; ++rp) { const Ctx c = mkctx(); const Args* A = kargs(); unsigned char* ws = A->ws; const bool ffn = kind != 1; const int jj = l >> 1;
          const bf16* wt = ffn ? (const bf16*)(ws + WS_W2T) + (size_t)((kind == 2 ? 4 : 0) + l) * 1024 * 2816 : ((l & 1) == 0 ? (const bf16*)(ws + WS_EVOUT) : (const bf16*)(ws + WS_ODOUT)) + (size_t)jj * 1024 * 1024;
          pg8::Gemm g{ffn ? (const bf16*)(ws + WS_ACT) : (const bf16*)(ws + WS_MIX), wt, M, DMODEL, ffn ? DFF : DMODEL}; pg8::StaticOrder S; S.init(M, DMODEL, c.G, c.bx);
          pg8::EpiResid E{(bf16*)(ws + WS_XB), (float*)(ws + WS_SSQ) + (size_t)(j + 1) * M * 4, rp < DUP_G2 ? 0.0f : (ffn ? 0.5f : 1.0f)};
          pg8::gemm_phase<pg8::EpiResid, pg8::StaticOrder, true, true>(lds, g, S, E); }
        GRID_SYNC();
#ifdef DUP_SYNC
        GRID_SYNC(); GRID_SYNC();
#endif
    }
    { const Ctx c = mkctx(); const Args* A = kargs(); float* out = A->out; const bf16* xb = (const bf16*)(A->ws + WS_XB); const float* ssq = (const float*)(A->ws + WS_SSQ) + (size_t)12 * M * 4; const f32x4* gf = (const f32x4*)A->in[I_FINN];
      for (int m = c.gw; m < M; m += c.NGW) { const float rs = pg8::row_rs(ssq, m); const v2u* xr = (const v2u*)(xb + (size_t)m * 1024) + c.lane; f32x4* orow = (f32x4*)(out + (size_t)m * 1024) + c.lane;
#pragma unroll
          for (int q = 0; q < 4; ++q) { const v2u w = xr[64 * q]; const f32x4 v = {bflo(w.x), bfhi(w.x), bflo(w.y), bfhi(w.y)}; orow[64 * q] = v * rs * gf[c.lane + 64 * q]; } } }
}

extern "C" void kernel_launch(void* const* d_in, const int* in_sizes, int n_in, void* d_out, int out_size, void* d_ws, size_t ws_size, hipStream_t stream) {
    static int grid = 0;
    if (grid == 0) {
        if (n_in != 21 || in_sizes[0] != M * DMODEL || out_size != M * DMODEL || ws_size < WS_END) { fprintf(stderr, "kernel_launch: unexpected shapes (n_in %d, in0 %d, out %d, ws %zu)\n", n_in, n_in > 0 ? in_sizes[0] : -1, out_size, ws_size); grid = -1; return; }
        int dev = 0, cus = 0, per_cu = 0;
        if (hipGetDevice(&dev) != hipSuccess || hipDeviceGetAttribute(&cus, hipDeviceAttributeMultiprocessorCount, dev) != hipSuccess) { grid = -1; return; }
        if (hipFuncSetAttribute((const void*)mega_fwd, hipFuncAttributeMaxDynamicSharedMemorySize, LDS_BYTES) != hipSuccess) { fprintf(stderr, "kernel_launch: hipFuncSetAttribute failed\n"); grid = -1; return; }
        if (hipOccupancyMaxActiveBlocksPerMultiprocessor(&per_cu, (const void*)mega_fwd, NWAVES * 64, LDS_BYTES) != hipSuccess || per_cu < 1) { fprintf(stderr, "kernel_launch: occupancy query says %d\n", per_cu); per_cu = 1; }
        (void)hipGetLastError();
        grid = cus * per_cu;
    }
    if (grid < 0) return;
    if (hipMemsetAsync((char*)d_ws + WS_BAR, 0, BAR_BYTES, stream) != hipSuccess) { fprintf(stderr, "kernel_launch: hipMemsetAsync failed\n"); return; }
    Args a{};
    for (int i = 0; i < 21; ++i) a.in[i] = (const float*)d_in[i];
    a.out = (float*)d_out; a.ws = (unsigned char*)d_ws;
    void* params[] = {&a};
    hipError_t e = hipLaunchCooperativeKernel((const void*)mega_fwd, dim3(grid), dim3(NWAVES * 64), params, LDS_BYTES, stream);
    if (e != hipSuccess) fprintf(stderr, "kernel_launch: cooperative launch failed: %s (grid %d)\n", hipGetErrorString(e), grid);
}
```

Before: 6.010 ms.

## Partition workspace and mixer work per XCD, batch prologue transposes and loads

Splits activation buffers into per-4096-row partitions with a padded pitch. It also adds XCD-local row ranges (R0/NR) so that mixer stages, attention, pooling and SGU operate on rows owned by each chiplet group, and adds a topology check at startup. The SwiGLU epilogue is rewritten to fold the row scale and share one reciprocal across element pairs. The prologue transposes and input conversion process two items per iteration to overlap loads. The aim is better L2/MALL locality per XCD and less latency-bound prologue work. The cost is more complex indexing and reliance on a specific 256-block, 8-XCD layout.

```diff
diff --git a/kernel.hip b/kernel.hip
--- a/kernel.hip
+++ b/kernel.hip
@@ -17,7 +17,7 @@
 __host__ __device__ __forceinline__ int perm32(int rho) { const int n = rho >> 4, i = rho & 15; return 8 * (i >> 2) + 4 * n + (i & 3); }
 
 struct Unit { int pm, pn; };
-struct Gemm { const bf16_t* A; const bf16_t* Bt; int M, N, K; };
+struct Gemm { const bf16_t* A; const bf16_t* Bt; int M, N, K; long xa; };
 
 struct StaticOrder {
     int nM, nN, nwg, G, c;
@@ -34,26 +34,41 @@
 __device__ __forceinline__ unsigned cvt_pk_bf16(float lo, float hi) { unsigned r; asm volatile("v_cvt_pk_bf16_f32 %0, %1, %2" : "=v"(r) : "v"(lo), "v"(hi)); return r; }
 typedef float f32x2 __attribute__((ext_vector_type(2)));
 __device__ __forceinline__ float row_rs(const float* ssq, int row) { const f32x4 p = *(const f32x4*)(ssq + 4 * (size_t)row); return __builtin_amdgcn_rsqf(((p[0] + p[1]) + (p[2] + p[3])) * (1.0f / 1024.0f) + 1e-6f); }
-__device__ __forceinline__ float silu_f(float g) { return g * __builtin_amdgcn_rcpf(1.0f + __builtin_amdgcn_exp2f(-1.4426950408889634f * g)); }
+typedef float f32x2 __attribute__((ext_vector_type(2)));
+__device__ __forceinline__ f32x2 swiglu2(f32x2 g, f32x2 u, float nl, float rs2) {
+    f32x2 t = g * nl; t.x = __builtin_fminf(t.x, 60.0f); t.y = __builtin_fminf(t.y, 60.0f);
+    f32x2 d; d.x = __builtin_amdgcn_exp2f(t.x); d.y = __builtin_amdgcn_exp2f(t.y); d = d + 1.0f;
+    const float r = __builtin_amdgcn_rcpf(d.x * d.y);
+    const f32x2 ri = (f32x2){d.y, d.x} * r;
+    return (g * u) * (ri * rs2);
+}
 struct EpiSwiGLU {
     static constexpr bool PERM = true, AFTER_DRAIN = false;
-    bf16_t* O; int ldc; const float* ssq;
+    bf16_t* O_; int ldc; const float* ssq; long xo;
     __device__ __forceinline__ void operator()(const f32x4 (&acc)[2][2][4][2], const Unit& u, int wr, int wc, int fr, int fq) const {
+        bf16_t* O = O_ + (long)(u.pm >> 4) * xo;
         const int row0 = u.pm * BM + wr * 64 + fr, col0 = u.pn * HALF + wc * 32 + 8 * fq;
+        float rsv[2][4];
 #pragma unroll
         for (int ai = 0; ai < 2; ++ai)
 #pragma unroll
-            for (int m = 0; m < 4; ++m) { const int row = row0 + ai * HALF + m * 16; const float rs = row_rs(ssq, row);
-                const f32x4 g0 = acc[ai][0][m][0] * rs, g1 = acc[ai][0][m][1] * rs, u0 = acc[ai][1][m][0] * rs, u1 = acc[ai][1][m][1] * rs;
-                u32x4 w; w.x = cvt_pk_bf16(silu_f(g0[0]) * u0[0], silu_f(g0[1]) * u0[1]); w.y = cvt_pk_bf16(silu_f(g0[2]) * u0[2], silu_f(g0[3]) * u0[3]);
-                w.z = cvt_pk_bf16(silu_f(g1[0]) * u1[0], silu_f(g1[1]) * u1[1]); w.w = cvt_pk_bf16(silu_f(g1[2]) * u1[2], silu_f(g1[3]) * u1[3]);
+            for (int m = 0; m < 4; ++m) rsv[ai][m] = row_rs(ssq, row0 + ai * HALF + m * 16);
+#pragma unroll
+        for (int ai = 0; ai < 2; ++ai)
+#pragma unroll
+            for (int m = 0; m < 4; ++m) { const int row = row0 + ai * HALF + m * 16; const float rs = rsv[ai][m], nl = -1.4426950408889634f * rs, rs2 = rs * rs;
+                const f32x4 g0 = acc[ai][0][m][0], g1 = acc[ai][0][m][1], u0 = acc[ai][1][m][0], u1 = acc[ai][1][m][1];
+                const f32x2 a = swiglu2((f32x2){g0[0], g0[1]}, (f32x2){u0[0], u0[1]}, nl, rs2), b = swiglu2((f32x2){g0[2], g0[3]}, (f32x2){u0[2], u0[3]}, nl, rs2);
+                const f32x2 c = swiglu2((f32x2){g1[0], g1[1]}, (f32x2){u1[0], u1[1]}, nl, rs2), d = swiglu2((f32x2){g1[2], g1[3]}, (f32x2){u1[2], u1[3]}, nl, rs2);
+                u32x4 w; w.x = cvt_pk_bf16(a.x, a.y); w.y = cvt_pk_bf16(b.x, b.y); w.z = cvt_pk_bf16(c.x, c.y); w.w = cvt_pk_bf16(d.x, d.y);
                 *(u32x4*)(O + (size_t)row * ldc + col0) = w; }
     }
 };
 struct EpiRowScale {
     static constexpr bool PERM = true, AFTER_DRAIN = false;
-    bf16_t* O; int ldc; const float* ssq;
+    bf16_t* O_; int ldc; const float* ssq; long xo;
     __device__ __forceinline__ void operator()(const f32x4 (&acc)[2][2][4][2], const Unit& u, int wr, int wc, int fr, int fq) const {
+        bf16_t* O = O_ + (long)(u.pm >> 4) * xo;
         const int row0 = u.pm * BM + wr * 64 + fr, col0 = u.pn * BM + wc * 32 + 8 * fq;
 #pragma unroll
         for (int ai = 0; ai < 2; ++ai)
@@ -130,7 +145,7 @@
 #pragma unroll
                 for (int n = 0; n < 2; ++n) acc[a][b][m][n] = (f32x4){0.f, 0.f, 0.f, 0.f};
     bf16x8 At[4][2], B0[2][2], B1[2][2];
-    const char* cA = (const char*)g.A + (size_t)cur.pm * tstep; const char* cB = (const char*)g.Bt + (size_t)cur.pn * tstep;
+    const char* cA = (const char*)g.A + (size_t)cur.pm * tstep + (long)(cur.pm >> 4) * g.xa; const char* cB = (const char*)g.Bt + (size_t)cur.pn * tstep;
     S.a_ready(cur);
     if constexpr (SP2) {
         PG8_STAGE(PG8_SB(0, 0), cB, voffB); PG8_STAGE(PG8_SB(0, 1), cB + hstep, voffB); PG8_STAGE(PG8_SA(0, 0), cA, voffA); PG8_STAGE(PG8_SA(0, 1), cA + hstep, voffA);
@@ -147,7 +162,7 @@
     }
     for (;;) {
         const bool has_next = S.next(ui + 1, nxt);
-        const char* nA = has_next ? (const char*)g.A + (size_t)nxt.pm * tstep : cA; const char* nB = has_next ? (const char*)g.Bt + (size_t)nxt.pn * tstep : cB;
+        const char* nA = has_next ? (const char*)g.A + (size_t)nxt.pm * tstep + (long)(nxt.pm >> 4) * g.xa : cA; const char* nB = has_next ? (const char*)g.Bt + (size_t)nxt.pn * tstep : cB;
         for (int t = 0; t < nt; t += 2) {
             const bool last = (t == nt - 2);
             const char* a1 = cA + (size_t)(t + 1) * kstep;
@@ -445,10 +460,11 @@
 constexpr size_t WS_ODIN = 149 * MiB;
 constexpr size_t WS_ODOUT = 155 * MiB;
 constexpr size_t WS_XB = 160 * MiB;
-constexpr size_t WS_ACT = 224 * MiB;
-constexpr size_t WS_PROJ = 224 * MiB;
-constexpr size_t WS_MIX = 368 * MiB;
-constexpr size_t WS_BAR = 440 * MiB, BAR_BYTES = 16384;
+constexpr size_t WS_PART = 224 * MiB, PART_BYTES = 26 * MiB, PART_E = PART_BYTES / 2;
+constexpr size_t WS_ACT = WS_PART;
+constexpr size_t WS_PROJ = WS_PART;
+constexpr size_t WS_MIX = WS_PART + 18 * MiB;
+constexpr size_t WS_BAR = 440 * MiB, BAR_BYTES = 32768;
 constexpr size_t WS_END = 441 * MiB;
 constexpr int RING_BYTES = 131072, PTAB_BYTES = 4096, MISC_OFF = RING_BYTES + PTAB_BYTES, LDS_BYTES = 147456;
 
@@ -459,6 +475,7 @@
 typedef unsigned v2u __attribute__((ext_vector_type(2)));
 typedef float f32x4 __attribute__((ext_vector_type(4)));
 typedef short bf16x8 __attribute__((ext_vector_type(8)));
+__device__ __forceinline__ long prow(int row, int pitch) { return (long)(row >> 12) * (long)PART_E + (long)(row & 4095) * pitch; }
 #define LDS_WAIT() asm volatile("s_waitcnt lgkmcnt(0)" ::: "memory")
 __device__ __forceinline__ unsigned f2bf(float f) { unsigned u = __builtin_bit_cast(unsigned, f); return (u + 0x7fffu + ((u >> 16) & 1u)) >> 16; }
 __device__ __forceinline__ unsigned pk2(float lo, float hi) { return pg8::cvt_pk_bf16(lo, hi); }
@@ -547,40 +564,54 @@
 
 enum { I_X = 0, I_F1N, I_F1WI, I_F1WO, I_MIXN, I_F2N, I_F2WI, I_F2WO, I_EVWI, I_EVCONV, I_EVQN, I_EVKN, I_EVWO, I_ODWI, I_ODPW, I_ODPS, I_ODSN, I_ODSW, I_ODSB, I_ODWO, I_FINN };
 
-__device__ __forceinline__ void tr_item(const float* W, int ldw, const float* gain, bf16* WT, int dstK, int koff, int k0, int n0, int drow, LAS float* scr, int lane) {
-#pragma unroll 16
-    for (int i = 0; i < 32; ++i) { const int kk = 2 * i + (lane >> 5); float w = W[(size_t)(k0 + kk) * ldw + n0 + (lane & 31)]; if (gain) w *= gain[k0 + kk]; scr[kk * 33 + (lane & 31)] = w; }
+struct TrItem { const float* W; const float* gain; bf16* WT; int ldw, dstK, koff, k0, n0, drow; };
+__device__ __forceinline__ TrItem tr_decode(const Args& a, int it) {
+    unsigned char* ws = a.ws;
+    constexpr int N_W1 = 8 * 2816, N_W2 = 8 * 1408, N_EI = 2 * 1152, N_EO = 2 * 512, N_OI = 2 * 768;
+    TrItem t; t.gain = nullptr; t.koff = 0; int r = it, nblk, mode = 0;
+    if (r < N_W1) { const int m = r / 2816; r -= m * 2816; const int l = m & 3, f2 = m >> 2; t.W = a.in[f2 ? I_F2WI : I_F1WI] + (size_t)l * 1024 * 5632; t.gain = a.in[f2 ? I_F2N : I_F1N] + l * 1024;
+        t.WT = (bf16*)(ws + WS_W1T) + (size_t)m * 5632 * 1024; t.ldw = 5632; t.dstK = 1024; nblk = 176; mode = 1; }
+    else if ((r -= N_W1) < N_W2) { const int m = r / 1408; r -= m * 1408; const int l = m & 3, f2 = m >> 2; t.W = a.in[f2 ? I_F2WO : I_F1WO] + (size_t)l * 2816 * 1024;
+        t.WT = (bf16*)(ws + WS_W2T) + (size_t)m * 1024 * 2816; t.ldw = 1024; t.dstK = 2816; nblk = 32; }
+    else if ((r -= N_W2) < N_EI) { const int j = r / 1152; r -= j * 1152; t.W = a.in[I_EVWI] + (size_t)j * 1024 * 2304; t.gain = a.in[I_MIXN] + (2 * j) * 1024;
+        t.WT = (bf16*)(ws + WS_EVIN) + (size_t)j * 2304 * 1024; t.ldw = 2304; t.dstK = 1024; nblk = 72; }
+    else if ((r -= N_EI) < N_EO) { const int j = r / 512; r -= j * 512; t.W = a.in[I_EVWO] + (size_t)j * 1024 * 1024;
+        t.WT = (bf16*)(ws + WS_EVOUT) + (size_t)j * 1024 * 1024; t.ldw = 1024; t.dstK = 1024; nblk = 32; }
+    else if ((r -= N_EO) < N_OI) { const int j = r / 768; r -= j * 768; t.W = a.in[I_ODWI] + (size_t)j * 1024 * 1536; t.gain = a.in[I_MIXN] + (2 * j + 1) * 1024;
+        t.WT = (bf16*)(ws + WS_ODIN) + (size_t)j * 1536 * 1024; t.ldw = 1536; t.dstK = 1024; nblk = 48; }
+    else { r -= N_OI; const int j = r / 256; r -= j * 256; t.W = a.in[I_ODWO] + (size_t)j * 1024 * 1024 + (size_t)512 * 1024;
+        t.WT = (bf16*)(ws + WS_ODOUT) + (size_t)j * 1024 * 1024; t.ldw = 1024; t.dstK = 1024; t.koff = 512; nblk = 32; }
+    const int kb = r / nblk, nb = r - kb * nblk; t.k0 = 64 * kb; t.n0 = 32 * nb; t.drow = t.n0;
+    if (mode == 1) { const int nn = t.n0 < 2816 ? t.n0 : t.n0 - 2816; t.drow = (nn >> 7) * 256 + (nn & 127) + (t.n0 < 2816 ? 0 : 128); }
+    return t;
+}
+__device__ __forceinline__ void tr_load(const TrItem& t, float (&v)[32], int lane) {
+#pragma unroll
+    for (int i = 0; i < 32; ++i) { const int kk = 2 * i + (lane >> 5); v[i] = t.W[(size_t)(t.k0 + kk) * t.ldw + t.n0 + (lane & 31)]; }
+}
+__device__ __forceinline__ void tr_store(const TrItem& t, const float (&v)[32], LAS float* scr, int lane) {
+#pragma unroll
+    for (int i = 0; i < 32; ++i) { const int kk = 2 * i + (lane >> 5); float w = v[i]; if (t.gain) w *= t.gain[t.k0 + kk]; scr[kk * 33 + (lane & 31)] = w; }
     LDS_WAIT(); asm volatile("" ::: "memory");
     const int c = lane & 7;
 #pragma unroll
     for (int j = 0; j < 4; ++j) { const int n = (lane >> 3) + 8 * j; const LAS float* s = scr + (8 * c) * 33 + n;
         v4u o; o.x = pk2(s[0 * 33], s[1 * 33]); o.y = pk2(s[2 * 33], s[3 * 33]); o.z = pk2(s[4 * 33], s[5 * 33]); o.w = pk2(s[6 * 33], s[7 * 33]);
-        *(GAS v4u*)(WT + (size_t)(drow + n) * dstK + koff + k0 + 8 * c) = o; }
+        *(GAS v4u*)(t.WT + (size_t)(t.drow + n) * t.dstK + t.koff + t.k0 + 8 * c) = o; }
     LDS_WAIT(); asm volatile("" ::: "memory");
 }
 
 __device__ __forceinline__ void p0_prologue(const Args& a, LAS unsigned char* lds, int gw, int NGW, int gtid, int GT, int wave, int lane) {
     unsigned char* ws = a.ws;
     LAS float* scr = (LAS float*)(lds + wave * 16384);
-    constexpr int N_W1 = 8 * 2816, N_W2 = 8 * 1408, N_EI = 2 * 1152, N_EO = 2 * 512, N_OI = 2 * 768, N_OO = 2 * 256, NITEMS = N_W1 + N_W2 + N_EI + N_EO + N_OI + N_OO;
-    for (int it = gw; it < NITEMS; it += NGW) {
-        int r = it; const float* W; const float* gain = nullptr; bf16* WT; int ldw, dstK, koff = 0, nblk, mode = 0;
-        if (r < N_W1) { const int m = r / 2816; r -= m * 2816; const int l = m & 3, f2 = m >> 2; W = a.in[f2 ? I_F2WI : I_F1WI] + (size_t)l * 1024 * 5632; gain = a.in[f2 ? I_F2N : I_F1N] + l * 1024;
-            WT = (bf16*)(ws + WS_W1T) + (size_t)m * 5632 * 1024; ldw = 5632; dstK = 1024; nblk = 176; mode = 1; }
-        else if ((r -= N_W1) < N_W2) { const int m = r / 1408; r -= m * 1408; const int l = m & 3, f2 = m >> 2; W = a.in[f2 ? I_F2WO : I_F1WO] + (size_t)l * 2816 * 1024;
-            WT = (bf16*)(ws + WS_W2T) + (size_t)m * 1024 * 2816; ldw = 1024; dstK = 2816; nblk = 32; }
-        else if ((r -= N_W2) < N_EI) { const int j = r / 1152; r -= j * 1152; W = a.in[I_EVWI] + (size_t)j * 1024 * 2304; gain = a.in[I_MIXN] + (2 * j) * 1024;
-            WT = (bf16*)(ws + WS_EVIN) + (size_t)j * 2304 * 1024; ldw = 2304; dstK = 1024; nblk = 72; }
-        else if ((r -= N_EI) < N_EO) { const int j = r / 512; r -= j * 512; W = a.in[I_EVWO] + (size_t)j * 1024 * 1024;
-            WT = (bf16*)(ws + WS_EVOUT) + (size_t)j * 1024 * 1024; ldw = 1024; dstK = 1024; nblk = 32; }
-        else if ((r -= N_EO) < N_OI) { const int j = r / 768; r -= j * 768; W = a.in[I_ODWI] + (size_t)j * 1024 * 1536; gain = a.in[I_MIXN] + (2 * j + 1) * 1024;
-            WT = (bf16*)(ws + WS_ODIN) + (size_t)j * 1536 * 1024; ldw = 1536; dstK = 1024; nblk = 48; }
-        else { r -= N_OI; const int j = r / 256; r -= j * 256; W = a.in[I_ODWO] + (size_t)j * 1024 * 1024 + (size_t)512 * 1024;
-            WT = (bf16*)(ws + WS_ODOUT) + (size_t)j * 1024 * 1024; ldw = 1024; dstK = 1024; koff = 512; nblk = 32; }
-        const int kb = r / nblk, nb = r - kb * nblk, k0 = 64 * kb, n0 = 32 * nb;
-        int drow = n0;
-        if (mode == 1) { const int nn = n0 < 2816 ? n0 : n0 - 2816; drow = (nn >> 7) * 256 + (nn & 127) + (n0 < 2816 ? 0 : 128); }
-        tr_item(W, ldw, gain, WT, dstK, koff, k0, n0, drow, scr, lane);
+    constexpr int NITEMS = 8 * 2816 + 8 * 1408 + 2 * 1152 + 2 * 512 + 2 * 768 + 2 * 256;
+    for (int it = gw; it < NITEMS; it += 2 * NGW) {
+        const int it2 = it + NGW; const bool two = it2 < NITEMS;
+        const TrItem t0 = tr_decode(a, it), t1 = tr_decode(a, two ? it2 : it);
+        float v0[32], v1[32];
+        tr_load(t0, v0, lane); tr_load(t1, v1, lane);
+        tr_store(t0, v0, scr, lane);
+        if (two) tr_store(t1, v1, scr, lane);
     }
     for (int it = gw; it < 2048; it += NGW) {
         const int j = it >> 10, g = (it >> 8) & 3, cb = (it >> 4) & 15, n = (it & 15) * 64 + lane;
@@ -599,20 +630,28 @@
         *(v4u*)((bf16*)(ws + WS_ODOUT) + (size_t)j * 1024 * 1024 + (size_t)n * 1024 + g * 128 + cb * 8) = o;
     }
     { const float* x = a.in[I_X]; bf16* xb = (bf16*)(ws + WS_XB); float* ssq0 = (float*)(ws + WS_SSQ);
-      for (int m = gw; m < M; m += NGW) { const f32x4* xr = (const f32x4*)(x + (size_t)m * 1024) + lane; f32x4 v[4]; float s = 0.f;
-#pragma unroll
-          for (int j = 0; j < 4; ++j) { v[j] = xr[64 * j]; s += (v[j].x * v[j].x + v[j].y * v[j].y) + (v[j].z * v[j].z + v[j].w * v[j].w); }
-          s = wave_sum(s); if (lane == 0) *(f32x4*)(ssq0 + 4 * (size_t)m) = (f32x4){s, 0.f, 0.f, 0.f};
+      for (int m = gw; m < M; m += 2 * NGW) { const int m2 = m + NGW;
+          const f32x4* xr = (const f32x4*)(x + (size_t)m * 1024) + lane; const f32x4* xr2 = (const f32x4*)(x + (size_t)(m2 < M ? m2 : m) * 1024) + lane; f32x4 v[4], v2[4]; float s = 0.f, s2 = 0.f;
+#pragma unroll
+          for (int j = 0; j < 4; ++j) { v[j] = xr[64 * j]; v2[j] = xr2[64 * j]; }
+#pragma unroll
+          for (int j = 0; j < 4; ++j) { s += (v[j].x * v[j].x + v[j].y * v[j].y) + (v[j].z * v[j].z + v[j].w * v[j].w); s2 += (v2[j].x * v2[j].x + v2[j].y * v2[j].y) + (v2[j].z * v2[j].z + v2[j].w * v2[j].w); }
+          s = wave_sum(s); s2 = wave_sum(s2);
+          if (lane == 0) *(f32x4*)(ssq0 + 4 * (size_t)m) = (f32x4){s, 0.f, 0.f, 0.f};
           v2u* o8 = (v2u*)(xb + (size_t)m * 1024) + lane;
 #pragma unroll
-          for (int j = 0; j < 4; ++j) { v2u w; w.x = pk2(v[j].x, v[j].y); w.y = pk2(v[j].z, v[j].w); o8[64 * j] = w; } } }
+          for (int j = 0; j < 4; ++j) { v2u w; w.x = pk2(v[j].x, v[j].y); w.y = pk2(v[j].z, v[j].w); o8[64 * j] = w; }
+          if (m2 < M) { if (lane == 0) *(f32x4*)(ssq0 + 4 * (size_t)m2) = (f32x4){s2, 0.f, 0.f, 0.f};
+              v2u* o82 = (v2u*)(xb + (size_t)m2 * 1024) + lane;
+#pragma unroll
+              for (int j = 0; j < 4; ++j) { v2u w; w.x = pk2(v2[j].x, v2[j].y); w.y = pk2(v2[j].z, v2[j].w); o82[64 * j] = w; } } } }
     { const f32x4* s = (const f32x4*)a.in[I_ODSW]; v2u* o = (v2u*)(ws + WS_SGUW); for (int i = gtid; i < 2 * 4 * 128 * 128 / 4; i += GT) { const f32x4 v = s[i]; v2u w; w.x = pk2(v.x, v.y); w.y = pk2(v.z, v.w); o[i] = w; } }
 }
 
-__device__ __forceinline__ void even_prep(bf16* proj, bf16* mix, const float* qg, const float* kg, const float* convw, int gtid, int GT) {
-    for (int it = gtid; it < M * 80; it += GT) {
-        const int tok = it / 80, r = it - tok * 80, h = r >> 3, sub = r & 7;
-        bf16* p = proj + (size_t)tok * EV_IN + 1536 + h * 64 + sub * 8;
+__device__ __forceinline__ void even_qk(bf16* proj, const float* qg, const float* kg, int R0, int NR, int lt, int NT) {
+    for (int it = lt; it < NR * 80; it += NT) {
+        const int tl = it / 80, tok = R0 + tl, r = it - tl * 80, h = r >> 3, sub = r & 7;
+        bf16* p = proj + prow(tok, EV_IN) + 1536 + h * 64 + sub * 8;
         const v4u w = *(const v4u*)p; float x[8]; UNPACK8(x, w);
         float s = 0.f;
 #pragma unroll
@@ -633,9 +672,11 @@
         v4u ow; ow.x = pk2(o[0], o[1]); ow.y = pk2(o[2], o[3]); ow.z = pk2(o[4], o[5]); ow.w = pk2(o[6], o[7]);
         *(v4u*)p = ow;
     }
-    for (int it = gtid; it < M * 64; it += GT) {
-        const int tok = it >> 6, c = (it & 63) * 8, t = tok & (SEQ - 1);
-        const bf16* pr = proj + (size_t)tok * EV_IN + c;
+}
+__device__ __forceinline__ void even_conv(const bf16* proj, bf16* mix, const float* convw, int R0, int NR, int lt, int NT) {
+    for (int it = lt; it < NR * 64; it += NT) {
+        const int tok = R0 + (it >> 6), c = (it & 63) * 8, t = tok & (SEQ - 1);
+        const bf16* pr = proj + prow(tok, EV_IN) + c;
         const v4u zero = (v4u){0u, 0u, 0u, 0u};
         const v4u wb = *(const v4u*)pr, wc1 = *(const v4u*)(pr + 512), wh1 = *(const v4u*)(pr + 1024);
         const v4u wc0 = t > 0 ? *(const v4u*)(pr - EV_IN + 512) : zero, wh0 = t > 0 ? *(const v4u*)(pr - EV_IN + 1024) : zero;
@@ -648,7 +689,7 @@
 #pragma unroll
         for (int e = 0; e < 8; ++e) o[e] = gb[e] * (w0[e] * (c0[e] * h0[e]) + w1[e] * (c1[e] * h1[e]) + w2[e] * (c2[e] * h2[e]));
         v4u ow; ow.x = pk2(o[0], o[1]); ow.y = pk2(o[2], o[3]); ow.z = pk2(o[4], o[5]); ow.w = pk2(o[6], o[7]);
-        *(v4u*)(mix + (size_t)tok * 1024 + c) = ow;
+        *(v4u*)(mix + prow(tok, 1024) + c) = ow;
     }
 }
 
@@ -670,10 +711,10 @@
     ow.z = pk2(acc[4] * inv - xs[4], acc[5] * inv - xs[5]); ow.w = pk2(acc[6] * inv - xs[6], acc[7] * inv - xs[7]);
     *(v4u*)mp = ow;
 }
-__device__ __forceinline__ void odd_pool(const bf16* proj, bf16* mix, int gw, int NGW, int lane) {
-    for (int wi = gw; wi < M; wi += NGW) {
-        const int g = wi & 3, tok = (wi >> 2) * 4 + (lane >> 4), c = g * 128 + (lane & 15) * 8, t = tok & (SEQ - 1);
-        const bf16* pb = proj + (size_t)(tok - t) * OD_IN + c; bf16* mp = mix + (size_t)tok * 1024 + c;
+__device__ __forceinline__ void odd_pool(const bf16* proj, bf16* mix, int R0, int NR, int w, int NW, int lane) {
+    for (int wi = w; wi < NR; wi += NW) {
+        const int g = wi & 3, tok = R0 + (wi >> 2) * 4 + (lane >> 4), c = g * 128 + (lane & 15) * 8, t = tok & (SEQ - 1);
+        const bf16* pb = proj + prow(tok - t, OD_IN) + c; bf16* mp = mix + prow(tok, 1024) + c;
         if (g == 0) pool_item<1>(pb, mp, t); else if (g == 1) pool_item<2>(pb, mp, t); else if (g == 2) pool_item<4>(pb, mp, t); else pool_item<8>(pb, mp, t);
     }
 }
@@ -681,7 +722,7 @@
 __device__ __forceinline__ void sgu_chunk(int ch, const bf16* proj, const bf16* sguw, const float* norm_g, const float* b_s, bf16* mix, LAS unsigned char* lds, int tid, int lane, int wave) {
     LAS float* rstd = (LAS float*)lds;
     LAS unsigned short* vnT = (LAS unsigned short*)(lds + 512);
-    const size_t row0 = (size_t)ch * 128;
+    const size_t row0 = 0; proj += prow(ch * 128, OD_IN); mix += prow(ch * 128, 1024);
     const int q = tid >> 2, part = tid & 3, fr = lane & 15, fq = lane >> 4;
     { const bf16* vp = proj + (row0 + q) * OD_IN + 1024 + part * 128; float s = 0.f;
 #pragma unroll 4
@@ -718,91 +759,107 @@
     }
 }
 
-struct Ctx { int tid, lane, wave, G, bx, vcu, gw, NGW, gtid, GT; };
-__device__ __forceinline__ Ctx mkctx() {
+#define LB_SUB(j) (3456 + 64 * (j))
+#define LB_GEN(j) (4480 + 64 * (j))
+struct Ctx { int tid, lane, wave, G, vb, bi, nb, R0, NR, w, NW, lt, NT; };
+__device__ __forceinline__ Ctx mkctx(LAS unsigned char* lds) {
     Ctx c; int t = threadIdx.x; asm volatile("" : "+v"(t)); int g = gridDim.x, b = blockIdx.x; asm volatile("" : "+s"(g), "+s"(b));
-    c.tid = t; c.lane = t & 63; c.wave = __builtin_amdgcn_readfirstlane(t >> 6); c.G = g; c.bx = b;
-    c.vcu = (g % 8 == 0) ? (b % 8) * (g / 8) + b / 8 : b;
-    c.gw = c.vcu * NWAVES + c.wave; c.NGW = g * NWAVES; c.gtid = b * (NWAVES * 64) + t; c.GT = g * NWAVES * 64; return c;
+    volatile LAS unsigned* MISC = (volatile LAS unsigned*)(lds + MISC_OFF);
+    const int loc = __builtin_amdgcn_readfirstlane((int)MISC[4]), xv = __builtin_amdgcn_readfirstlane((int)MISC[6]), rank = __builtin_amdgcn_readfirstlane((int)MISC[7]);
+    c.tid = t; c.lane = t & 63; c.wave = __builtin_amdgcn_readfirstlane(t >> 6); c.G = g;
+    const int vcu = (g % 8 == 0) ? (b % 8) * (g / 8) + b / 8 : b;
+    c.vb = loc ? rank * 8 + xv : b;
+    c.bi = loc ? rank : vcu; c.nb = loc ? 32 : g; c.R0 = loc ? 4096 * xv : 0; c.NR = loc ? 4096 : M;
+    c.w = c.bi * NWAVES + c.wave; c.NW = c.nb * NWAVES; c.lt = c.bi * (NWAVES * 64) + t; c.NT = c.nb * NWAVES * 64; return c;
 }
 __device__ __forceinline__ const Args* kargs() { auto p = __builtin_amdgcn_kernarg_segment_ptr(); asm volatile("" : "+s"(p)); return (const Args*)p; }
 #define CG_SYNC() do { asm volatile("s_waitcnt vmcnt(0) lgkmcnt(0)" ::: "memory"); __syncthreads(); cg::this_grid().sync(); __builtin_amdgcn_fence(__ATOMIC_ACQUIRE, "agent"); asm volatile("s_waitcnt vmcnt(0)" ::: "memory"); } while (0)
-#define GRID_SYNC() do { XcdBarrier b_; b_.bar = (unsigned*)(kargs()->ws + WS_BAR); b_.x = xb_xcc_id(); b_.st = (volatile LAS unsigned*)(lds + MISC_OFF); xcd_barrier(b_); } while (0)
+__device__ __forceinline__ void seam(LAS unsigned char* lds) {
+    volatile LAS unsigned* MISC = (volatile LAS unsigned*)(lds + MISC_OFF);
+    unsigned* bar = (unsigned*)(kargs()->ws + WS_BAR);
+    if (__builtin_amdgcn_readfirstlane((int)MISC[4])) {
+        asm volatile("s_waitcnt vmcnt(0)" ::: "memory");
+        __syncthreads();
+        if (threadIdx.x == 0) {
+            __builtin_amdgcn_s_waitcnt(0);
+            const unsigned x = MISC[5];
+            const unsigned old = xb_add(&bar[LB_SUB(x)], 1u), gen = old >> 5;
+            if ((old & 31u) == 31u) xb_add(&bar[LB_GEN(x)], 1u);
+            else XB_SPIN(xb_ld(&bar[LB_GEN(x)]) == gen, bar);
+            __builtin_amdgcn_fence(__ATOMIC_ACQUIRE, "agent");
+            asm volatile("s_waitcnt vmcnt(0)" ::: "memory");
+        }
+        __syncthreads();
+    } else { XcdBarrier b_; b_.bar = bar; b_.x = xb_xcc_id(); b_.st = MISC; xcd_barrier(b_); }
+}
+#define GRID_SYNC() seam(lds)
 
 __global__ void __launch_bounds__(NWAVES * 64, 2) mega_fwd(Args args_unused) {
     extern __shared__ __attribute__((aligned(16))) unsigned char lds_raw[];
     LAS unsigned char* lds = (LAS unsigned char*)lds_raw;
-    if (threadIdx.x == 0) { ((volatile LAS unsigned*)(lds + MISC_OFF))[0] = 0u; ((volatile LAS unsigned*)(lds + MISC_OFF))[1] = 0u; }
+    if (threadIdx.x == 0) {
+        volatile LAS unsigned* MISC = (volatile LAS unsigned*)(lds + MISC_OFF); unsigned* bar = (unsigned*)(kargs()->ws + WS_BAR);
+        const unsigned x = xb_xcc_id(); const unsigned rank = xb_add(&bar[XB_XCNT(x)], 1u);
+        MISC[0] = 0u; MISC[1] = 0u; MISC[4] = 0u; MISC[5] = x; MISC[6] = 0u; MISC[7] = rank;
+    }
     __syncthreads();
-    (void)xcd_barrier_post((unsigned*)(kargs()->ws + WS_BAR), (volatile LAS unsigned*)(lds + MISC_OFF));
-#ifndef DUP_P0
-#define DUP_P0 0
-#endif
-    for (int rp = 0; rp <= DUP_P0; ++rp) { const Ctx c = mkctx(); const Args* A = kargs(); p0_prologue(*A, lds, c.gw, c.NGW, c.gtid, c.GT, c.wave, c.lane); }
+    for (int rp = 0; rp <= 0; ++rp) { const Ctx c = mkctx(lds); const Args* A = kargs(); p0_prologue(*A, lds, c.w, c.NW, c.lt, c.NT, c.wave, c.lane); }
     CG_SYNC();
+    if (threadIdx.x == 0) {
+        volatile LAS unsigned* MISC = (volatile LAS unsigned*)(lds + MISC_OFF); unsigned* bar = (unsigned*)(kargs()->ws + WS_BAR);
+        const unsigned x = MISC[5]; unsigned npop = 0u, below = 0u; bool ok = gridDim.x == 256u;
+        for (unsigned j = 0; j < 16; ++j) { const unsigned cnt = xb_ld(&bar[XB_XCNT(j)]); if (cnt) { ++npop; ok = ok && cnt == 32u; if (j < x) ++below; } }
+        ok = ok && npop == 8u && MISC[7] < 32u;
+        MISC[6] = below; MISC[4] = ok ? 1u : 0u;
+    }
+    __syncthreads();
 
     for (int j = 0; j < 12; ++j) {
         const int l = j / 3, kind = j - 3 * l;
         if (kind != 1) {
             const int wi = (kind == 2 ? 4 : 0) + l;
-#ifndef DUP_G1
-#define DUP_G1 0
-#endif
-            for (int rp = 0; rp <= DUP_G1; ++rp) { const Ctx c = mkctx(); const Args* A = kargs(); unsigned char* ws = A->ws;
-              pg8::Gemm g{(const bf16*)(ws + WS_XB), (const bf16*)(ws + WS_W1T) + (size_t)wi * 5632 * 1024, M, 2 * DFF, DMODEL}; pg8::StaticOrder S; S.init(M, 2 * DFF, c.G, c.bx);
-              pg8::EpiSwiGLU E{(bf16*)(ws + WS_ACT), DFF, (const float*)(ws + WS_SSQ) + (size_t)j * M * 4};
+            { const Ctx c = mkctx(lds); const Args* A = kargs(); unsigned char* ws = A->ws;
+              pg8::Gemm g{(const bf16*)(ws + WS_XB), (const bf16*)(ws + WS_W1T) + (size_t)wi * 5632 * 1024, M, 2 * DFF, DMODEL, 0}; pg8::StaticOrder S; S.init(M, 2 * DFF, c.G, c.vb);
+              pg8::EpiSwiGLU E{(bf16*)(ws + WS_ACT), DFF, (const float*)(ws + WS_SSQ) + (size_t)j * M * 4, (long)PART_E - 4096L * DFF};
               pg8::gemm_phase<pg8::EpiSwiGLU, pg8::StaticOrder, true, true>(lds, g, S, E); }
             GRID_SYNC();
         } else {
             const int jj = l >> 1; const bool even = (l & 1) == 0;
-#ifndef DUP_G3
-#define DUP_G3 0
-#endif
-            for (int rp = 0; rp <= DUP_G3; ++rp) { const Ctx c = mkctx(); const Args* A = kargs(); unsigned char* ws = A->ws; const int N = even ? EV_IN : OD_IN;
+            { const Ctx c = mkctx(lds); const Args* A = kargs(); unsigned char* ws = A->ws; const int N = even ? EV_IN : OD_IN;
               const bf16* wt = even ? (const bf16*)(ws + WS_EVIN) + (size_t)jj * EV_IN * 1024 : (const bf16*)(ws + WS_ODIN) + (size_t)jj * OD_IN * 1024;
-              pg8::Gemm g{(const bf16*)(ws + WS_XB), wt, M, N, DMODEL}; pg8::StaticOrder S; S.init(M, N, c.G, c.bx);
-              pg8::EpiRowScale E{(bf16*)(ws + WS_PROJ), N, (const float*)(ws + WS_SSQ) + (size_t)j * M * 4};
+              pg8::Gemm g{(const bf16*)(ws + WS_XB), wt, M, N, DMODEL, 0}; pg8::StaticOrder S; S.init(M, N, c.G, c.vb);
+              pg8::EpiRowScale E{(bf16*)(ws + WS_PROJ), N, (const float*)(ws + WS_SSQ) + (size_t)j * M * 4, (long)PART_E - 4096L * N};
               pg8::gemm_phase<pg8::EpiRowScale, pg8::StaticOrder, true, true>(lds, g, S, E); }
             GRID_SYNC();
             if (even) {
-                { const Ctx c = mkctx(); const Args* A = kargs(); unsigned char* ws = A->ws;
-                  even_prep((bf16*)(ws + WS_PROJ), (bf16*)(ws + WS_MIX), A->in[I_EVQN] + jj * 64, A->in[I_EVKN] + jj * 64, A->in[I_EVCONV] + jj * 3 * 512, c.gtid, c.GT); }
+                { const Ctx c = mkctx(lds); const Args* A = kargs(); unsigned char* ws = A->ws;
+                  even_qk((bf16*)(ws + WS_PROJ), A->in[I_EVQN] + jj * 64, A->in[I_EVKN] + jj * 64, c.R0, c.NR, c.lt, c.NT);
+                  even_conv((const bf16*)(ws + WS_PROJ), (bf16*)(ws + WS_MIX), A->in[I_EVCONV] + jj * 3 * 512, c.R0, c.NR, c.lt, c.NT); }
                 GRID_SYNC();
-#ifndef DUP_ATTN
-#define DUP_ATTN 0
-#endif
-                for (int rp = 0; rp <= DUP_ATTN; ++rp) { const Ctx c = mkctx(); const Args* A = kargs(); unsigned char* ws = A->ws; const attn_body::bf16* PROJ = (const attn_body::bf16*)(ws + WS_PROJ); attn_body::bf16* MIX = (attn_body::bf16*)(ws + WS_MIX);
-                  for (int ui = c.vcu; ui < 1024; ui += c.G) {
-                      const int bh = ui >> 3, qb = ui & 7, b = bh >> 3, h = bh & 7, kvh = h >> 2;
-                      attn_body::attn_unit<8>(b, qb, PROJ + 1536 + h * 64, PROJ + 2048 + kvh * 64, PROJ + 2176 + kvh * 64, MIX + 512 + h * 64, (char*)lds_raw);
+                { const Ctx c = mkctx(lds); const Args* A = kargs(); unsigned char* ws = A->ws; const attn_body::bf16* PROJ = (const attn_body::bf16*)(ws + WS_PROJ); attn_body::bf16* MIX = (attn_body::bf16*)(ws + WS_MIX);
+                  const int NU = (c.NR >> 11) * 64, b0 = c.R0 >> 11;
+                  for (int ui = c.bi; ui < NU; ui += c.nb) {
+                      const int b = b0 + (ui >> 6), h = (ui >> 3) & 7, qb = ui & 7, kvh = h >> 2;
+                      const attn_body::bf16* Pp = PROJ + (long)(b >> 1) * (long)PART_E; attn_body::bf16* Mp = MIX + (long)(b >> 1) * (long)PART_E;
+                      attn_body::attn_unit<8>(b & 1, qb, Pp + 1536 + h * 64, Pp + 2048 + kvh * 64, Pp + 2176 + kvh * 64, Mp + 512 + h * 64, (char*)lds_raw);
                   } }
             } else {
-                { const Ctx c = mkctx(); const Args* A = kargs(); unsigned char* ws = A->ws; odd_pool((const bf16*)(ws + WS_PROJ), (bf16*)(ws + WS_MIX), c.gw, c.NGW, c.lane); }
-#ifndef DUP_SGU
-#define DUP_SGU 0
-#endif
-                for (int rp = 0; rp <= DUP_SGU; ++rp)
-                { const Ctx c = mkctx(); const Args* A = kargs(); unsigned char* ws = A->ws;
-                  for (int ch = c.vcu; ch < 256; ch += c.G)
+                { const Ctx c = mkctx(lds); const Args* A = kargs(); unsigned char* ws = A->ws; odd_pool((const bf16*)(ws + WS_PROJ), (bf16*)(ws + WS_MIX), c.R0, c.NR, c.w, c.NW, c.lane); }
+                { const Ctx c = mkctx(lds); const Args* A = kargs(); unsigned char* ws = A->ws;
+                  for (int ch = (c.R0 >> 7) + c.bi; ch < ((c.R0 + c.NR) >> 7); ch += c.nb)
                       sgu_chunk(ch, (const bf16*)(ws + WS_PROJ), (const bf16*)(ws + WS_SGUW) + (size_t)jj * 4 * 128 * 128, A->in[I_ODSN] + jj * 512, A->in[I_ODSB] + jj * 512, (bf16*)(ws + WS_MIX), lds, c.tid, c.lane, c.wave); }
             }
             GRID_SYNC();
         }
-#ifndef DUP_G2
-#define DUP_G2 0
-#endif
-        for (int rp = 0; rp <= DUP_G2; ++rp) { const Ctx c = mkctx(); const Args* A = kargs(); unsigned char* ws = A->ws; const bool ffn = kind != 1; const int jj = l >> 1;
+        { const Ctx c = mkctx(lds); const Args* A = kargs(); unsigned char* ws = A->ws; const bool ffn = kind != 1; const int jj = l >> 1;
           const bf16* wt = ffn ? (const bf16*)(ws + WS_W2T) + (size_t)((kind == 2 ? 4 : 0) + l) * 1024 * 2816 : ((l & 1) == 0 ? (const bf16*)(ws + WS_EVOUT) : (const bf16*)(ws + WS_ODOUT)) + (size_t)jj * 1024 * 1024;
-          pg8::Gemm g{ffn ? (const bf16*)(ws + WS_ACT) : (const bf16*)(ws + WS_MIX), wt, M, DMODEL, ffn ? DFF : DMODEL}; pg8::StaticOrder S; S.init(M, DMODEL, c.G, c.bx);
-          pg8::EpiResid E{(bf16*)(ws + WS_XB), (float*)(ws + WS_SSQ) + (size_t)(j + 1) * M * 4, rp < DUP_G2 ? 0.0f : (ffn ? 0.5f : 1.0f)};
+          pg8::Gemm g{ffn ? (const bf16*)(ws + WS_ACT) : (const bf16*)(ws + WS_MIX), wt, M, DMODEL, ffn ? DFF : DMODEL, 2 * ((long)PART_E - 4096L * (ffn ? DFF : DMODEL))}; pg8::StaticOrder S; S.init(M, DMODEL, c.G, c.vb);
+          pg8::EpiResid E{(bf16*)(ws + WS_XB), (float*)(ws + WS_SSQ) + (size_t)(j + 1) * M * 4, ffn ? 0.5f : 1.0f};
           pg8::gemm_phase<pg8::EpiResid, pg8::StaticOrder, true, true>(lds, g, S, E); }
         GRID_SYNC();
-#ifdef DUP_SYNC
-        GRID_SYNC(); GRID_SYNC();
-#endif
-    }
-    { const Ctx c = mkctx(); const Args* A = kargs(); float* out = A->out; const bf16* xb = (const bf16*)(A->ws + WS_XB); const float* ssq = (const float*)(A->ws + WS_SSQ) + (size_t)12 * M * 4; const f32x4* gf = (const f32x4*)A->in[I_FINN];
-      for (int m = c.gw; m < M; m += c.NGW) { const float rs = pg8::row_rs(ssq, m); const v2u* xr = (const v2u*)(xb + (size_t)m * 1024) + c.lane; f32x4* orow = (f32x4*)(out + (size_t)m * 1024) + c.lane;
+    }
+    { const Ctx c = mkctx(lds); const Args* A = kargs(); float* out = A->out; const bf16* xb = (const bf16*)(A->ws + WS_XB); const float* ssq = (const float*)(A->ws + WS_SSQ) + (size_t)12 * M * 4; const f32x4* gf = (const f32x4*)A->in[I_FINN];
+      for (int mi = c.w; mi < c.NR; mi += c.NW) { const int m = c.R0 + mi; const float rs = pg8::row_rs(ssq, m); const v2u* xr = (const v2u*)(xb + (size_t)m * 1024) + c.lane; f32x4* orow = (f32x4*)(out + (size_t)m * 1024) + c.lane;
 #pragma unroll
           for (int q = 0; q < 4; ++q) { const v2u w = xr[64 * q]; const f32x4 v = {bflo(w.x), bfhi(w.x), bflo(w.y), bfhi(w.y)}; orow[64 * q] = v * rs * gf[c.lane + 64 * q]; } } }
 }
```

Result: faster. 5.661 ms (-5.8%).
